# Kernel tuning notes

Hardware: AMD Instinct MI355X
Metric: run time of the kernel (lower is better)

## Reference

```python
"""Hybrid bidirectional encoder trunk with Hymba-style parallel head groups.

Per layer: RMSNorm -> one combined input projection whose columns are split between
(A) grouped-query attention (per-head RMS-normalised q/k, 2-D axial rotary positions,
bidirectional, swept over 128-query blocks) and (B) a bidirectional order-2 Hyena
operator (width-3 centred short convolutions, two-sided implicit long filters applied
via zero-padded FFT). Each mixer output is RMS-normalised with its own gain,
concatenated over head groups and mapped by one output projection; residual add.
Then RMSNorm -> squared-ReLU MLP -> residual add. One final RMSNorm.

Inputs : x (BATCH, SEQ, D_MODEL) float32, plus per-layer parameters (leading DEPTH axis).
Output : (BATCH, SEQ, D_MODEL)
"""
import math
import jax, jax.numpy as jnp
from jax import lax

D_MODEL = 1024
BATCH = 2
SEQ = 8192
DEPTH = 1

D_MIX = D_MODEL
HEAD_DIM = 64
ATT_WIDTH = D_MIX // 2
N_Q_HEADS = ATT_WIDTH // HEAD_DIM
N_KV_HEADS = 2
Q_WIDTH = N_Q_HEADS * HEAD_DIM
KV_WIDTH = N_KV_HEADS * HEAD_DIM
HY_WIDTH = D_MIX - ATT_WIDTH
HY_ORDER = 2
IN_PROJ_WIDTH = Q_WIDTH + 2 * KV_WIDTH + (HY_ORDER + 1) * HY_WIDTH
D_FF = 4 * D_MODEL

GRID_W = 64
Q_BLOCK = 128
ROPE_THETA = 10000.0

SHORT_CONV = 3
FILTER_EMB = 33
FILTER_HIDDEN = 64
N_DIRS = 2
N_FILT = HY_ORDER * N_DIRS * HY_WIDTH
SHORT_DECAY_PCT = 0.3
LONG_DECAY_PCT = 1.5
DECAY_TARGET = 1e-2

EPS = 1e-6


def rms_norm(x, g):
    xf = x.astype(jnp.float32)
    y = xf * lax.rsqrt(jnp.mean(xf * xf, axis=-1, keepdims=True) + EPS)
    return (y * g.astype(jnp.float32)).astype(x.dtype)


def axial_rope_tables(seq_len):
    rows = seq_len // GRID_W
    row = jnp.repeat(jnp.arange(rows, dtype=jnp.float32), GRID_W)
    col = jnp.tile(jnp.arange(GRID_W, dtype=jnp.float32), rows)
    half = HEAD_DIM // 2
    inv_freq = ROPE_THETA ** (-jnp.arange(0, half, 2, dtype=jnp.float32) / half)
    ang_r = row[:, None] * inv_freq[None, :]
    ang_c = col[:, None] * inv_freq[None, :]
    return (jnp.cos(ang_r), jnp.sin(ang_r), jnp.cos(ang_c), jnp.sin(ang_c))


def _rotate(x, cos, sin):
    x1, x2 = jnp.split(x, 2, axis=-1)
    cos = cos[None, :, None, :]
    sin = sin[None, :, None, :]
    return jnp.concatenate([x1 * cos - x2 * sin, x2 * cos + x1 * sin], axis=-1)


def apply_axial_rope(x, cos_r, sin_r, cos_c, sin_c):
    xf = x.astype(jnp.float32)
    half = HEAD_DIM // 2
    out = jnp.concatenate([_rotate(xf[..., :half], cos_r, sin_r),
                           _rotate(xf[..., half:], cos_c, sin_c)], axis=-1)
    return out.astype(x.dtype)


def block_attention(q, k, v):
    b, seq_len = q.shape[0], q.shape[1]
    n_blocks = seq_len // Q_BLOCK
    group = N_Q_HEADS // N_KV_HEADS
    scale = HEAD_DIM ** -0.5
    qb = q.reshape(b, n_blocks, Q_BLOCK, N_KV_HEADS, group, HEAD_DIM).transpose(1, 0, 2, 3, 4, 5)

    def one_block(q_blk):
        s = jnp.einsum('bqkgd,bskd->bkgqs', q_blk, k, preferred_element_type=jnp.float32) * scale
        p = jax.nn.softmax(s, axis=-1).astype(v.dtype)
        return jnp.einsum('bkgqs,bskd->bqkgd', p, v)

    o = lax.map(one_block, qb)
    return o.transpose(1, 0, 2, 3, 4, 5).reshape(b, seq_len, Q_WIDTH)


def short_conv(u, w, bias):
    c = u.shape[-1]
    y = lax.conv_general_dilated(u, w[:, None, :], window_strides=(1,), padding=[(1, 1)],
                                 dimension_numbers=('NWC', 'WIO', 'NWC'), feature_group_count=c)
    return y + bias


def hyena_filters_freq(seq_len, w1, b1, w2, b2, w3, b3, w4, freq, deltas):
    f32 = jnp.float32
    w1, b1, w2, b2, w3, b3, w4, freq, deltas = [a.astype(f32) for a in (w1, b1, w2, b2, w3, b3, w4, freq, deltas)]
    t = jnp.linspace(0.0, 1.0, seq_len, dtype=f32)[:, None]
    bands = (FILTER_EMB - 1) // 2
    w_ang = 2.0 * math.pi * jnp.arange(seq_len, dtype=f32) / seq_len
    band_f = jnp.linspace(1e-4, bands - 1, bands, dtype=f32)
    ang = w_ang[:, None] * band_f[None, :]
    z = jnp.concatenate([t, jnp.cos(ang), -jnp.sin(ang)], axis=-1)
    h = jnp.sin(freq * (z @ w1 + b1))
    h = jnp.sin(freq * (h @ w2 + b2))
    h = jnp.sin(freq * (h @ w3 + b3))
    h = h @ w4
    h = h * jnp.exp(-t * jnp.abs(deltas)[None, :])
    h = h.reshape(seq_len, HY_ORDER, N_DIRS, HY_WIDTH)
    fwd = h[:, :, 0]
    bwd = h[:, :, 1]
    taps = jnp.concatenate([fwd, jnp.zeros((1, HY_ORDER, HY_WIDTH), f32), bwd[:0:-1]], axis=0)
    taps = taps / jnp.sum(jnp.abs(taps), axis=0, keepdims=True)
    return jnp.fft.rfft(taps, axis=0)


def fft_long_conv(z, taps_f):
    seq_len = z.shape[1]
    zf = jnp.fft.rfft(z.astype(jnp.float32), n=2 * seq_len, axis=1)
    return jnp.fft.irfft(zf * taps_f[None], n=2 * seq_len, axis=1)[:, :seq_len]


def hyena_mixer(u, conv_w, conv_b, w1, b1, w2, b2, w3, b3, w4, freq, deltas, skip_d):
    seq_len = u.shape[1]
    uc = short_conv(u, conv_w, conv_b)
    v, x1, x2 = jnp.split(uc, HY_ORDER + 1, axis=-1)
    taps_f = hyena_filters_freq(seq_len, w1, b1, w2, b2, w3, b3, w4, freq, deltas)
    zz = v.astype(jnp.float32)
    gates = (x1, x2)
    for n in range(HY_ORDER):
        conv = fft_long_conv(zz, taps_f[:, n]) + skip_d[n].astype(jnp.float32) * zz
        zz = gates[n].astype(jnp.float32) * conv
    return zz.astype(u.dtype)


def setup_inputs(seed: int = 0) -> dict:
    key = jax.random.key(seed)
    ks = jax.random.split(key, 24)
    f32 = jnp.float32

    def nrm(k, shape, scale):
        return jax.random.normal(k, shape, f32) * scale

    def gain(k, shape):
        return 1.0 + 0.02 * jax.random.normal(k, shape, f32)

    min_decay = math.log(DECAY_TARGET) / LONG_DECAY_PCT
    max_decay = math.log(DECAY_TARGET) / SHORT_DECAY_PCT
    base = jnp.tile(jnp.linspace(min_decay, max_decay, HY_WIDTH, dtype=f32), HY_ORDER * N_DIRS)

    return {
        'x': jax.random.normal(ks[0], (BATCH, SEQ, D_MODEL), f32),
        'norm1_g': gain(ks[1], (DEPTH, D_MODEL)),
        'w_in': nrm(ks[2], (DEPTH, D_MODEL, IN_PROJ_WIDTH), D_MODEL ** -0.5),
        'q_norm_g': gain(ks[3], (DEPTH, HEAD_DIM)),
        'k_norm_g': gain(ks[4], (DEPTH, HEAD_DIM)),
        'hy_conv_w': nrm(ks[5], (DEPTH, SHORT_CONV, (HY_ORDER + 1) * HY_WIDTH), SHORT_CONV ** -0.5),
        'hy_conv_b': nrm(ks[6], (DEPTH, (HY_ORDER + 1) * HY_WIDTH), 0.02),
        'filt_w1': nrm(ks[7], (DEPTH, FILTER_EMB, FILTER_HIDDEN), FILTER_EMB ** -0.5),
        'filt_b1': nrm(ks[8], (DEPTH, FILTER_HIDDEN), 0.02),
        'filt_w2': nrm(ks[9], (DEPTH, FILTER_HIDDEN, FILTER_HIDDEN), FILTER_HIDDEN ** -0.5),
        'filt_b2': nrm(ks[10], (DEPTH, FILTER_HIDDEN), 0.02),
        'filt_w3': nrm(ks[11], (DEPTH, FILTER_HIDDEN, FILTER_HIDDEN), FILTER_HIDDEN ** -0.5),
        'filt_b3': nrm(ks[12], (DEPTH, FILTER_HIDDEN), 0.02),
        'filt_w4': nrm(ks[13], (DEPTH, FILTER_HIDDEN, N_FILT), FILTER_HIDDEN ** -0.5),
        'filt_freq': gain(ks[14], (DEPTH, FILTER_HIDDEN)),
        'filt_deltas': base[None, :] + 0.05 * jax.random.normal(ks[15], (DEPTH, N_FILT), f32),
        'hy_skip_d': nrm(ks[16], (DEPTH, HY_ORDER, HY_WIDTH), 0.1),
        'attn_out_g': gain(ks[17], (DEPTH, ATT_WIDTH)),
        'hy_out_g': gain(ks[18], (DEPTH, HY_WIDTH)),
        'w_out': nrm(ks[19], (DEPTH, D_MIX, D_MODEL), D_MIX ** -0.5),
        'norm2_g': gain(ks[20], (DEPTH, D_MODEL)),
        'w_mlp_in': nrm(ks[21], (DEPTH, D_MODEL, D_FF), D_MODEL ** -0.5),
        'w_mlp_out': nrm(ks[22], (DEPTH, D_FF, D_MODEL), D_FF ** -0.5),
        'final_g': gain(ks[23], (D_MODEL,)),
    }


def reference(x, norm1_g, w_in, q_norm_g, k_norm_g, hy_conv_w, hy_conv_b,
              filt_w1, filt_b1, filt_w2, filt_b2, filt_w3, filt_b3, filt_w4,
              filt_freq, filt_deltas, hy_skip_d, attn_out_g, hy_out_g, w_out,
              norm2_g, w_mlp_in, w_mlp_out, final_g):
    b, seq_len = x.shape[0], x.shape[1]
    cos_r, sin_r, cos_c, sin_c = axial_rope_tables(seq_len)
    h = x
    for i in range(DEPTH):
        a = rms_norm(h, norm1_g[i])
        proj = a @ w_in[i]
        q, k, v, u = jnp.split(proj, [Q_WIDTH, Q_WIDTH + KV_WIDTH, Q_WIDTH + 2 * KV_WIDTH], axis=-1)
        q = rms_norm(q.reshape(b, seq_len, N_Q_HEADS, HEAD_DIM), q_norm_g[i])
        k = rms_norm(k.reshape(b, seq_len, N_KV_HEADS, HEAD_DIM), k_norm_g[i])
        v = v.reshape(b, seq_len, N_KV_HEADS, HEAD_DIM)
        q = apply_axial_rope(q, cos_r, sin_r, cos_c, sin_c)
        k = apply_axial_rope(k, cos_r, sin_r, cos_c, sin_c)
        att = block_attention(q, k, v)
        hy = hyena_mixer(u, hy_conv_w[i], hy_conv_b[i], filt_w1[i], filt_b1[i], filt_w2[i],
                         filt_b2[i], filt_w3[i], filt_b3[i], filt_w4[i], filt_freq[i],
                         filt_deltas[i], hy_skip_d[i])
        mix = jnp.concatenate([rms_norm(att, attn_out_g[i]), rms_norm(hy, hy_out_g[i])], axis=-1)
        h = h + mix @ w_out[i]
        m = rms_norm(h, norm2_g[i])
        h = h + jnp.square(jax.nn.relu(m @ w_mlp_in[i])) @ w_mlp_out[i]
    return rms_norm(h, final_g)
```

## Files before the change

kernel.hip:

```cpp
#include <hip/hip_runtime.h>
#include <cstdio>
#include <cstdint>
namespace pg8 {
#define PG8_LAS __attribute__((address_space(3)))
typedef unsigned short bf16_t;
typedef short bf16x8 __attribute__((ext_vector_type(8)));
typedef float f32x4 __attribute__((ext_vector_type(4)));
typedef unsigned u32x4 __attribute__((ext_vector_type(4)));
constexpr int BM = 256, BK = 64, HALF = 128, HTB = HALF * BK * 2  , STAGE_BYTES = 8 * HTB, NXCD = 8, WGM = 8;

__host__ __device__ __forceinline__ int lds_byte(int r, int c) { const int st = (r >> 4) * 2 + (c >> 5), rr = r & 15, cc = c & 31, ob = rr * 64 + cc * 2; return st * 1024 + (ob ^ (((ob >> 9) & 1) << 5)); }
__host__ __device__ __forceinline__ void stage_rc(int b, int& R, int& C) { const int st = b / 1024, sb = b % 1024, swz = sb ^ (((sb >> 9) & 1) << 5); R = (st >> 1) * 16 + swz / 64; C = (st & 1) * 32 + (swz % 64) / 2; }
__host__ __device__ __forceinline__ int perm32(int rho) { const int n = rho >> 4, i = rho & 15; return 8 * (i >> 2) + 4 * n + (i & 3); }

struct Unit { int pm, pn; };
struct Gemm { const bf16_t* A; const bf16_t* Bt; int M, N, K; };

struct StaticOrder {
    int nM, nN, nwg, G, c;
    __host__ __device__ void init(int M, int N, int G_, int c_) { nM = M / BM; nN = N / BM; nwg = nM * nN; G = G_; c = c_; }
    __host__ __device__ bool next(int i, Unit& u) const {
        const long L = (long)i * G + c; if (L >= nwg) return false;
        int wgid = (int)L; { const int q = nwg / NXCD, r = nwg % NXCD, xcd = wgid % NXCD, off = wgid / NXCD; wgid = (xcd < r ? xcd * (q + 1) : r * (q + 1) + (xcd - r) * q) + off; }
        const int nig = WGM * nN, gid = wgid / nig, fm = gid * WGM, gsz = (nM - fm) < WGM ? (nM - fm) : WGM;
        u.pm = fm + ((wgid % nig) % gsz); u.pn = (wgid % nig) / gsz; return true;
    }
    __device__ __forceinline__ void a_ready(const Unit&) const {}
    __device__ __forceinline__ void done(const Unit&) const {}
};

__device__ __forceinline__ unsigned cvt_pk_bf16(float lo, float hi) { unsigned r; asm volatile("v_cvt_pk_bf16_f32 %0, %1, %2" : "=v"(r) : "v"(lo), "v"(hi)); return r; }
typedef float f32x2 __attribute__((ext_vector_type(2)));
__device__ __forceinline__ f32x2 gelu_pk(f32x2 v) {
    const f32x2 av = __builtin_elementwise_abs(v), d = av * 0.2316418882f + 1.0f;
    f32x2 t; t.x = __builtin_amdgcn_rcpf(d.x); t.y = __builtin_amdgcn_rcpf(d.y);
    f32x2 q = t * 0.5307027145f + (-0.7265760135f); q = q * t + 0.7107068705f; q = q * t + (-0.142248368f); q = q * t + 0.127414796f; q = q * t;
    const f32x2 s = (v * v) * (-0.72134752044f);
    f32x2 e; e.x = __builtin_amdgcn_exp2f(s.x); e.y = __builtin_amdgcn_exp2f(s.y);
    const f32x2 m = v * (q * e), r = v - m;
    f32x2 o; o.x = v.x < 0.f ? m.x : r.x; o.y = v.y < 0.f ? m.y : r.y; return o;
}

template <int ACT  > struct EpiBf16 {
    static constexpr bool PERM = true, AFTER_DRAIN = false; static_assert(ACT == 0 || ACT == 2, "EpiBf16: ACT is 0 (none) or 2 (squared relu)");
    bf16_t* O; int ldc; const float* bias; int split_cols; size_t split_stride; float scale0;
    __device__ __forceinline__ void operator()(const f32x4 (&acc)[2][2][4][2], const Unit& u, int wr, int wc, int fr, int fq) const {
        const int row0 = u.pm * BM + wr * 64 + fr; int colt = u.pn * BM; bf16_t* base = O;
        float sc = 1.f; if (split_cols) { const int t = colt / split_cols; base += (size_t)t * split_stride; colt -= t * split_cols; if (t == 0) sc = scale0; }
        const int col0 = colt + wc * 32 + 8 * fq, bcol0 = u.pn * BM + wc * 32 + 8 * fq;
        f32x4 bv[2][2];
#pragma unroll
        for (int bj = 0; bj < 2; ++bj)
#pragma unroll
            for (int n = 0; n < 2; ++n) bv[bj][n] = bias ? *(const f32x4*)(bias + bcol0 + bj * HALF + 4 * n) : (f32x4){0.f, 0.f, 0.f, 0.f};
#pragma unroll
        for (int ai = 0; ai < 2; ++ai)
#pragma unroll
            for (int m = 0; m < 4; ++m) { bf16_t* rowp = base + (size_t)(row0 + ai * HALF + m * 16) * ldc + col0;
#pragma unroll
                for (int bj = 0; bj < 2; ++bj) { f32x4 v0 = acc[ai][bj][m][0] + bv[bj][0], v1 = acc[ai][bj][m][1] + bv[bj][1];
                    if (ACT == 2) { v0 = __builtin_elementwise_max(v0, (f32x4){0.f, 0.f, 0.f, 0.f}); v1 = __builtin_elementwise_max(v1, (f32x4){0.f, 0.f, 0.f, 0.f}); v0 = v0 * v0; v1 = v1 * v1; }
                    v0 = v0 * sc; v1 = v1 * sc; u32x4 w; w.x = cvt_pk_bf16(v0[0], v0[1]); w.y = cvt_pk_bf16(v0[2], v0[3]); w.z = cvt_pk_bf16(v1[0], v1[1]); w.w = cvt_pk_bf16(v1[2], v1[3]);
                    *(u32x4*)(rowp + bj * HALF) = w; } }
    }
};

struct EpiResF32 {
    static constexpr bool PERM = false, AFTER_DRAIN = false;
    const float* base; float* out; int ldc;
    __device__ __forceinline__ void operator()(const f32x4 (&acc)[2][2][4][2], const Unit& u, int wr, int wc, int fr, int fq) const {
        const int row0 = u.pm * BM + wr * 64 + fr, col0 = u.pn * BM + wc * 32 + 4 * fq;
#pragma unroll
        for (int ai = 0; ai < 2; ++ai)
#pragma unroll
            for (int m = 0; m < 4; ++m) { const size_t off = (size_t)(row0 + ai * HALF + m * 16) * ldc + col0;
#pragma unroll
                for (int bj = 0; bj < 2; ++bj)
#pragma unroll
                    for (int n = 0; n < 2; ++n) { const size_t o = off + bj * HALF + n * 16; const f32x4 bs = *(const f32x4*)(base + o); *(f32x4*)(out + o) = bs + acc[ai][bj][m][n]; } }
    }
};
struct EpiInProj {
    static constexpr bool PERM = false, AFTER_DRAIN = false;
    bf16_t* Q; bf16_t* Kb; bf16_t* Vb; float* UT; const float* gq; const float* gk; float qscale;
    __device__ __forceinline__ void operator()(const f32x4 (&acc)[2][2][4][2], const Unit& u, int wr, int wc, int fr, int fq_) const {
        int fq = fq_; const int row0 = u.pm * BM + wr * 64 + fr;
        if (u.pn >= 3) {
            const int b = (u.pm * BM) >> 13; const int chb = (u.pn - 3) * 256 + wc * 32 + 4 * fq;
#pragma unroll
            for (int ai = 0; ai < 2; ++ai)
#pragma unroll
                for (int m = 0; m < 4; ++m) { const int t = (row0 + ai * HALF + m * 16) & 8191;
#pragma unroll
                    for (int bj = 0; bj < 2; ++bj)
#pragma unroll
                        for (int n = 0; n < 2; ++n) { float* p = UT + ((size_t)(b * 1536 + chb + bj * HALF + n * 16) * 8192 + t); const f32x4 v = acc[ai][bj][m][n];
                            p[0] = v[0]; p[8192] = v[1]; p[2 * 8192] = v[2]; p[3 * 8192] = v[3]; } }
            return;
        }
        asm volatile("" : "+v"(fq));
        const bool isv = (u.pn == 2 && wc >= 2), isq = (u.pn < 2);
        bf16_t* dst; int pitch, head;
        if (isq) { dst = Q; pitch = 512; head = u.pn * 4 + wc; } else if (!isv) { dst = Kb; pitch = 128; head = wc; } else { dst = Vb; pitch = 128; head = wc - 2; }
        const float* g = isq ? gq : gk;
        f32x4 gv[2][2]; float ifr[4];
#pragma unroll
        for (int bj = 0; bj < 2; ++bj)
#pragma unroll
            for (int n = 0; n < 2; ++n) gv[bj][n] = *(const f32x4*)(g + 32 * bj + 16 * n + 4 * fq);
#pragma unroll
        for (int e = 0; e < 4; ++e) ifr[e] = exp2f(-(float)(4 * fq + e) * (13.287712379549449f / 16.0f)) * 0.15915494309189535f;
        const float sc = isq ? qscale : 1.0f;
#pragma unroll
        for (int ai = 0; ai < 2; ++ai)
#pragma unroll
            for (int m = 0; m < 4; ++m) {
                const int row = row0 + ai * HALF + m * 16; const int t = row & 8191;
                f32x4 v[2][2];
#pragma unroll
                for (int bj = 0; bj < 2; ++bj)
#pragma unroll
                    for (int n = 0; n < 2; ++n) v[bj][n] = acc[ai][bj][m][n];
                if (!isv) {
                    float ss = 0.f;
#pragma unroll
                    for (int bj = 0; bj < 2; ++bj)
#pragma unroll
                        for (int n = 0; n < 2; ++n) { const f32x4 x = v[bj][n]; ss += (x[0] * x[0] + x[1] * x[1]) + (x[2] * x[2] + x[3] * x[3]); }
                    ss += __shfl_xor(ss, 16); ss += __shfl_xor(ss, 32);
                    const float rstd = 1.0f / sqrtf(ss * (1.0f / 64.0f) + 1e-6f);
#pragma unroll
                    for (int bj = 0; bj < 2; ++bj) {
                        const float pos = (float)(bj == 0 ? (t >> 6) : (t & 63));
                        const f32x4 x1 = v[bj][0] * rstd * gv[bj][0], x2 = v[bj][1] * rstd * gv[bj][1];
                        f32x4 o1, o2;
#pragma unroll
                        for (int e = 0; e < 4; ++e) { float a = pos * ifr[e]; a = a - floorf(a); const float cs = __builtin_amdgcn_cosf(a), sn = __builtin_amdgcn_sinf(a);
                            o1[e] = (x1[e] * cs - x2[e] * sn) * sc; o2[e] = (x2[e] * cs + x1[e] * sn) * sc; }
                        v[bj][0] = o1; v[bj][1] = o2;
                    }
                }
                bf16_t* rp = dst + (size_t)row * pitch + head * 64 + 4 * fq;
#pragma unroll
                for (int bj = 0; bj < 2; ++bj)
#pragma unroll
                    for (int n = 0; n < 2; ++n) { const f32x4 x = v[bj][n]; typedef unsigned u32x2v __attribute__((ext_vector_type(2))); u32x2v w; w.x = cvt_pk_bf16(x[0], x[1]); w.y = cvt_pk_bf16(x[2], x[3]);
                        *(u32x2v*)(rp + 32 * bj + 16 * n) = w; }
                __builtin_amdgcn_sched_barrier(0);
            }
    }
};

template <class Epi, class Sched, bool ALIGN_EPI = false, bool SP2 = false>
__device__ __forceinline__ void gemm_phase(PG8_LAS unsigned char* lds, const Gemm g, const Sched& S, const Epi& E) {
    int tid_ = threadIdx.x; asm volatile("" : "+v"(tid_));
    const int tid = tid_, wid = __builtin_amdgcn_readfirstlane(tid >> 6), lane = tid & 63, wr = wid >> 2, wc = wid & 3, fr = lane & 15, fq = lane >> 4;
    const int K = g.K, nt = K / BK;
    unsigned voffA[2], voffB[2];
#pragma unroll
    for (int i = 0; i < 2; ++i) { int R, C; stage_rc(tid * 16 + i * 8192, R, C); const int Rb = Epi::PERM ? ((R & ~31) + perm32(R & 31)) : R;
        voffA[i] = (unsigned)(R * K + C) * 2u; voffB[i] = (unsigned)(Rb * K + C) * 2u; }
    const size_t kstep = (size_t)(BK * 2);
    const size_t hstep = (size_t)HALF * K * 2;
    const size_t tstep = 2 * hstep;
    const unsigned ldsw = (unsigned)wid * 1024u;
    const int aoff = lds_byte(wr * 64 + fr, fq * 8), boff = lds_byte(wc * 32 + fr, fq * 8);
#define PG8_SA(b, h) (((b) * 2 + (h)) * HTB)
#define PG8_SB(b, h) ((4 + (b) * 2 + (h)) * HTB)
#define PG8_STAGE(bufoff, gbase, voff) do { _Pragma("unroll") for (int _i = 0; _i < 2; ++_i) \
        __builtin_amdgcn_global_load_lds((const unsigned*)((const char*)(gbase) + (voff)[_i]), (PG8_LAS unsigned*)(lds + (bufoff) + ldsw + _i * 8192), 16, 0, 0); } while (0)
#define PG8_LDA(dst, b, h) do { _Pragma("unroll") for (int m = 0; m < 4; ++m) _Pragma("unroll") for (int k = 0; k < 2; ++k) dst[m][k] = *(const PG8_LAS bf16x8*)(lds + PG8_SA(b, h) + aoff + m * 2048 + k * 1024); } while (0)
#define PG8_LDB(dst, b, h) do { _Pragma("unroll") for (int n = 0; n < 2; ++n) _Pragma("unroll") for (int k = 0; k < 2; ++k) dst[n][k] = *(const PG8_LAS bf16x8*)(lds + PG8_SB(b, h) + boff + n * 2048 + k * 1024); } while (0)
#define PG8_MMA(ai, bj, At, Bt) do { __builtin_amdgcn_s_setprio(1); _Pragma("unroll") for (int m = 0; m < 4; ++m) _Pragma("unroll") for (int n = 0; n < 2; ++n) _Pragma("unroll") for (int k = 0; k < 2; ++k) \
        acc[ai][bj][m][n] = __builtin_amdgcn_mfma_f32_16x16x32_bf16(Bt[n][k], At[m][k], acc[ai][bj][m][n], 0, 0, 0); __builtin_amdgcn_s_setprio(0); } while (0)
#define PG8_WAIT_V(n) asm volatile("s_waitcnt vmcnt(" #n ")" ::: "memory")
#define PG8_WAIT_L(n) asm volatile("s_waitcnt lgkmcnt(" #n ")" ::: "memory")
#define PG8_BAR __builtin_amdgcn_s_barrier()
#define PG8_SCHED __builtin_amdgcn_sched_barrier(0)
    Unit cur, nxt; int ui = 0;
    if (!S.next(0, cur)) return;
    f32x4 acc[2][2][4][2];
#pragma unroll
    for (int a = 0; a < 2; ++a)
#pragma unroll
        for (int b = 0; b < 2; ++b)
#pragma unroll
            for (int m = 0; m < 4; ++m)
#pragma unroll
                for (int n = 0; n < 2; ++n) acc[a][b][m][n] = (f32x4){0.f, 0.f, 0.f, 0.f};
    bf16x8 At[4][2], B0[2][2], B1[2][2];
    const char* cA = (const char*)g.A + (size_t)cur.pm * tstep; const char* cB = (const char*)g.Bt + (size_t)cur.pn * tstep;
    S.a_ready(cur);
    if constexpr (SP2) {
        PG8_STAGE(PG8_SB(0, 0), cB, voffB); PG8_STAGE(PG8_SB(0, 1), cB + hstep, voffB); PG8_STAGE(PG8_SA(0, 0), cA, voffA); PG8_STAGE(PG8_SA(0, 1), cA + hstep, voffA);
        if (wr == 1) PG8_BAR;
        PG8_WAIT_V(2); PG8_BAR;
        PG8_STAGE(PG8_SB(1, 0), cB + kstep, voffB); PG8_STAGE(PG8_SA(1, 0), cA + kstep, voffA); PG8_STAGE(PG8_SB(1, 1), cB + hstep + kstep, voffB);
        PG8_WAIT_V(6); PG8_BAR;
    } else {
        PG8_STAGE(PG8_SB(0, 0), cB, voffB); PG8_STAGE(PG8_SA(0, 0), cA, voffA); PG8_STAGE(PG8_SB(0, 1), cB + hstep, voffB); PG8_STAGE(PG8_SA(0, 1), cA + hstep, voffA);
        if (wr == 1) PG8_BAR;
        PG8_WAIT_V(4); PG8_BAR;
        PG8_STAGE(PG8_SB(1, 0), cB + kstep, voffB); PG8_STAGE(PG8_SA(1, 0), cA + kstep, voffA); PG8_STAGE(PG8_SB(1, 1), cB + hstep + kstep, voffB);
        PG8_WAIT_V(6); PG8_BAR;
    }
    for (;;) {
        const bool has_next = S.next(ui + 1, nxt);
        const char* nA = has_next ? (const char*)g.A + (size_t)nxt.pm * tstep : cA; const char* nB = has_next ? (const char*)g.Bt + (size_t)nxt.pn * tstep : cB;
        for (int t = 0; t < nt; t += 2) {
            const bool last = (t == nt - 2);
            const char* a1 = cA + (size_t)(t + 1) * kstep;
            const char* a2 = last ? nA : cA + (size_t)(t + 2) * kstep; const char* b2 = last ? nB : cB + (size_t)(t + 2) * kstep;
            const char* a3 = a2 + kstep; const char* b3 = b2 + kstep;
            if (last && has_next) S.a_ready(nxt);
            if constexpr (SP2) {
            PG8_LDB(B0, 0, 0); PG8_LDB(B1, 0, 1); PG8_SCHED; PG8_LDA(At, 0, 0); PG8_STAGE(PG8_SA(1, 1), a1 + hstep, voffA);
            PG8_WAIT_V(8); PG8_WAIT_L(0); PG8_BAR; PG8_MMA(0, 0, At, B0); PG8_MMA(0, 1, At, B1); PG8_BAR; PG8_SCHED;
            PG8_LDA(At, 0, 1); PG8_STAGE(PG8_SB(0, 0), b2, voffB); PG8_STAGE(PG8_SB(0, 1), b2 + hstep, voffB); PG8_STAGE(PG8_SA(0, 0), a2, voffA);
            PG8_WAIT_V(8); PG8_WAIT_L(0); PG8_BAR; PG8_MMA(1, 0, At, B0); PG8_MMA(1, 1, At, B1); PG8_BAR; PG8_SCHED;
            PG8_LDB(B0, 1, 0); PG8_LDB(B1, 1, 1); PG8_SCHED; PG8_LDA(At, 1, 0); PG8_STAGE(PG8_SA(0, 1), a2 + hstep, voffA);
            PG8_WAIT_V(8); PG8_WAIT_L(0); PG8_BAR; PG8_MMA(0, 0, At, B0); PG8_MMA(0, 1, At, B1); PG8_BAR; PG8_SCHED;
            PG8_LDA(At, 1, 1); PG8_STAGE(PG8_SB(1, 0), b3, voffB); PG8_STAGE(PG8_SB(1, 1), b3 + hstep, voffB); PG8_STAGE(PG8_SA(1, 0), a3, voffA);
            PG8_WAIT_V(8); PG8_WAIT_L(0); PG8_BAR; PG8_MMA(1, 0, At, B0); PG8_MMA(1, 1, At, B1); PG8_BAR; PG8_SCHED;
            } else {
            PG8_LDB(B0, 0, 0); PG8_SCHED; PG8_LDA(At, 0, 0); PG8_STAGE(PG8_SA(1, 1), a1 + hstep, voffA);
            PG8_WAIT_L(8); PG8_BAR; PG8_WAIT_L(0); PG8_MMA(0, 0, At, B0); PG8_BAR; PG8_SCHED;
            PG8_LDB(B1, 0, 1); PG8_STAGE(PG8_SB(0, 0), b2, voffB);
            PG8_BAR; PG8_WAIT_L(0); PG8_MMA(0, 1, At, B1); PG8_BAR;
            PG8_LDA(At, 0, 1); PG8_STAGE(PG8_SA(0, 0), a2, voffA);
            PG8_BAR; PG8_WAIT_L(0); PG8_MMA(1, 0, At, B0); PG8_BAR; PG8_SCHED;
            PG8_STAGE(PG8_SB(0, 1), b2 + hstep, voffB);
            PG8_WAIT_V(6); PG8_BAR; PG8_MMA(1, 1, At, B1); PG8_BAR;
            PG8_LDB(B0, 1, 0); PG8_SCHED; PG8_LDA(At, 1, 0); PG8_STAGE(PG8_SA(0, 1), a2 + hstep, voffA);
            PG8_WAIT_L(8); PG8_BAR; PG8_WAIT_L(0); PG8_MMA(0, 0, At, B0); PG8_BAR; PG8_SCHED;
            PG8_LDB(B1, 1, 1); PG8_STAGE(PG8_SB(1, 0), b3, voffB);
            PG8_BAR; PG8_WAIT_L(0); PG8_MMA(0, 1, At, B1); PG8_BAR;
            PG8_LDA(At, 1, 1); PG8_STAGE(PG8_SA(1, 0), a3, voffA);
            PG8_BAR; PG8_WAIT_L(0); PG8_MMA(1, 0, At, B0); PG8_BAR; PG8_SCHED;
            PG8_STAGE(PG8_SB(1, 1), b3 + hstep, voffB);
            PG8_WAIT_V(6); PG8_BAR; PG8_MMA(1, 1, At, B1); PG8_BAR;
            }
        }
        if constexpr (ALIGN_EPI) { if (wr == 0) PG8_BAR; }
        if constexpr (!Epi::AFTER_DRAIN) { E(acc, cur, wr, wc, fr, fq); S.done(cur); }
        if (!has_next) break;
#pragma unroll
        for (int a = 0; a < 2; ++a)
#pragma unroll
            for (int b = 0; b < 2; ++b)
#pragma unroll
                for (int m = 0; m < 4; ++m)
#pragma unroll
                    for (int n = 0; n < 2; ++n) acc[a][b][m][n] = (f32x4){0.f, 0.f, 0.f, 0.f};
        cur = nxt; cA = nA; cB = nB; ++ui;
        if constexpr (ALIGN_EPI) { if (wr == 1) PG8_BAR; }
    }
    PG8_WAIT_V(0);
    if constexpr (!ALIGN_EPI) { if (wr == 0) PG8_BAR; }
    PG8_BAR;
    if constexpr (Epi::AFTER_DRAIN) { E.fused(acc, cur, wr, wc, fr, fq, lds, wid, lane); S.done(cur); }
#undef PG8_SA
#undef PG8_SB
#undef PG8_STAGE
#undef PG8_LDA
#undef PG8_LDB
#undef PG8_MMA
#undef PG8_WAIT_V
#undef PG8_WAIT_L
#undef PG8_BAR
#undef PG8_SCHED
}
}

#ifndef PG8_SP2
#define PG8_SP2 true
#endif
#ifndef PG8_ALIGN
#define PG8_ALIGN true
#endif
#include <hip/hip_bf16.h>
#include <cmath>
namespace attn_body {
using bf16=__hip_bfloat16;
using bf16x8=__attribute__((ext_vector_type(8)))short;
using s16x4=__attribute__((ext_vector_type(4)))short;
using f32x16=__attribute__((ext_vector_type(16)))float;
using u32x4=__attribute__((ext_vector_type(4)))unsigned;
constexpr int BATCH=2,NHEAD=8,SEQ=8192,D=64,QP=512,KP=128,OP=512;
constexpr int NW=8,QBLK=32,QB=QBLK*NW,KVBLK=64,NQB=SEQ/QB;
constexpr int ATTN_UNIT_ROWS=QB;
__device__ __forceinline__ int crow(int r,int hi){return (r&3)+8*(r>>2)+4*hi;}
#define SBAR() __builtin_amdgcn_sched_barrier(0)
__device__ __forceinline__ void cmask(f32x16&p0,f32x16&p1,int jb,int qrel,int hi){
  const float NEG=-INFINITY; int kb=64*jb+4*hi;
  #pragma unroll
  for(int r=0;r<16;++r){int kv=kb+(r&3)+8*(r>>2); if(kv>qrel)p0[r]=NEG; if(kv+32>qrel)p1[r]=NEG;}
}

constexpr int NSLOT=3, SLOTB=8192;
constexpr int LDS_K=0, LDS_V=NSLOT*SLOTB, LDS_WS=2*NSLOT*SLOTB, LDS_OST=LDS_WS+NW*64*4, LDS_BYTES=LDS_OST+NW*4096;
constexpr float C2=0.125f*1.4426950408889634f;
__device__ __forceinline__ void glds16(const void*gsrc,unsigned lds_dst){unsigned keep;
  asm volatile("s_mov_b32 %0, m0\n\ts_mov_b32 m0, %2\n\ts_nop 0\n\tglobal_load_lds_dwordx4 %1, off\n\ts_mov_b32 m0, %0":"=&s"(keep):"v"(gsrc),"s"(lds_dst):"memory");}
__device__ __forceinline__ float max3f(float a,float b,float c){float r;asm("v_max3_f32 %0, %1, %2, %3":"=v"(r):"v"(a),"v"(b),"v"(c));return r;}
__device__ __forceinline__ float max2f(float a,float b){float r;asm("v_max_f32_e32 %0, %1, %2":"=v"(r):"v"(a),"v"(b));return r;}
__device__ __forceinline__ float fadd_s(float a,float b){float r;asm("v_add_f32_e32 %0, %1, %2":"=v"(r):"v"(a),"v"(b));return r;}
__device__ __forceinline__ float fsub_s(float a,float b){float r;asm("v_sub_f32_e32 %0, %1, %2":"=v"(r):"v"(a),"v"(b));return r;}
typedef float f32x2_t __attribute__((ext_vector_type(2))); typedef __bf16 bf16x2_t __attribute__((ext_vector_type(2)));
__device__ __forceinline__ unsigned cvtpk_s(float lo,float hi){f32x2_t v={lo,hi};bf16x2_t b=__builtin_convertvector(v,bf16x2_t);return __builtin_bit_cast(unsigned,b);}
#define WAIT_BAR(N) asm volatile("s_waitcnt vmcnt(" #N ") lgkmcnt(0)\n\ts_barrier":::"memory")

__device__ __forceinline__ void qkt(f32x16&p0,f32x16&p1,const char*Kslot,const bf16x8*qr,const f32x16&negm,int r32,int hi){
  const char*kb=Kslot+hi*1024+r32*16;
  #pragma unroll
  for(int d0=0;d0<4;++d0){
    const bf16x8 b0=*reinterpret_cast<const bf16x8*>(kb+d0*2048);
    const bf16x8 b1=*reinterpret_cast<const bf16x8*>(kb+d0*2048+512);
    if(d0==0){p0=__builtin_amdgcn_mfma_f32_32x32x16_bf16(b0,qr[0],negm,0,0,0);p1=__builtin_amdgcn_mfma_f32_32x32x16_bf16(b1,qr[0],negm,0,0,0);}
    else{p0=__builtin_amdgcn_mfma_f32_32x32x16_bf16(b0,qr[d0],p0,0,0,0);p1=__builtin_amdgcn_mfma_f32_32x32x16_bf16(b1,qr[d0],p1,0,0,0);}}
}
typedef __attribute__((address_space(3))) const char* lds_cptr;
typedef short v4i16_t __attribute__((ext_vector_type(4)));
__device__ __forceinline__ void kload8(bf16x8*kf,lds_cptr kp){
  kf[0]=*(const __attribute__((address_space(3))) bf16x8*)(kp);      kf[1]=*(const __attribute__((address_space(3))) bf16x8*)(kp+512);
  kf[2]=*(const __attribute__((address_space(3))) bf16x8*)(kp+2048); kf[3]=*(const __attribute__((address_space(3))) bf16x8*)(kp+2560);
  kf[4]=*(const __attribute__((address_space(3))) bf16x8*)(kp+4096); kf[5]=*(const __attribute__((address_space(3))) bf16x8*)(kp+4608);
  kf[6]=*(const __attribute__((address_space(3))) bf16x8*)(kp+6144); kf[7]=*(const __attribute__((address_space(3))) bf16x8*)(kp+6656);
}
__device__ __forceinline__ void kload2(bf16x8*kf,lds_cptr kp,int j){ kf[2*j]=*(const __attribute__((address_space(3))) bf16x8*)(kp+j*2048); kf[2*j+1]=*(const __attribute__((address_space(3))) bf16x8*)(kp+j*2048+512); }
__device__ __forceinline__ s16x4 vtr(lds_cptr p){ return __builtin_bit_cast(s16x4,__builtin_amdgcn_ds_read_tr16_b64_v4i16((__attribute__((address_space(3))) v4i16_t*)p)); }
__device__ __forceinline__ float rowmax(const f32x16&p0,const f32x16&p1){
  float a=max3f(p0[0],p0[1],p1[0]),b=max3f(p0[2],p0[3],p1[1]);a=max3f(a,p1[2],p1[3]);
  #pragma unroll
  for(int r=4;r<16;r+=4){a=max3f(a,p0[r],p0[r+1]);b=max3f(b,p0[r+2],p0[r+3]);a=max3f(a,p1[r],p1[r+1]);b=max3f(b,p1[r+2],p1[r+3]);}
  const float m=max2f(a,b);
  auto rr=__builtin_amdgcn_permlane32_swap(__float_as_uint(m),__float_as_uint(m),false,false);
  return max2f(__uint_as_float(rr[0]),__uint_as_float(rr[1]));
}
__device__ __forceinline__ void pv(f32x16*o,int vb,bf16x8 pa0,bf16x8 pa1,bf16x8 pa2,bf16x8 pa3){
  #pragma unroll
  for(int d0=0;d0<2;++d0){s16x4 lo[4],hi[4];
    #pragma unroll
    for(int ks=0;ks<4;++ks){
      asm volatile("ds_read_b64_tr_b16 %0,%1 offset:%c2":"=&v"(lo[ks]):"v"(vb),"i"(d0*4096+ks*1024):"memory");
      asm volatile("ds_read_b64_tr_b16 %0,%1 offset:%c2":"=&v"(hi[ks]):"v"(vb),"i"(d0*4096+ks*1024+512):"memory");}
    asm volatile("s_waitcnt lgkmcnt(0)":::"memory");SBAR();
    #define PK(k) (bf16x8){lo[k][0],lo[k][1],lo[k][2],lo[k][3],hi[k][0],hi[k][1],hi[k][2],hi[k][3]}
    o[d0]=__builtin_amdgcn_mfma_f32_32x32x16_bf16(pa0,PK(0),o[d0],0,0,0);
    o[d0]=__builtin_amdgcn_mfma_f32_32x32x16_bf16(pa1,PK(1),o[d0],0,0,0);
    o[d0]=__builtin_amdgcn_mfma_f32_32x32x16_bf16(pa2,PK(2),o[d0],0,0,0);
    o[d0]=__builtin_amdgcn_mfma_f32_32x32x16_bf16(pa3,PK(3),o[d0],0,0,0);
    #undef PK
  }
}

#ifndef ATTN_STORE16
#define ATTN_STORE16(p,v) (*(u32x4*)(p)=(v))
#endif
template<int THRL> __device__ __forceinline__ void attn_unit(int b,int h,int qb,const bf16*Q,const bf16*__restrict__ K,const bf16*__restrict__ V,bf16*O,char*shm){
  int tid_=threadIdx.x; asm volatile("":"+v"(tid_)); const int tid=tid_,lane=tid&63,r32=lane&31,hi=lane>>5; const int wid=__builtin_amdgcn_readfirstlane(tid>>6);
  const long rowbase=(long)b*SEQ; const int q0=qb*QB;
  const bf16*Qw=Q+(rowbase+q0+wid*QBLK)*QP+h*D;
  const bf16*Kh=K+rowbase*KP+(h>>2)*D,*Vh=V+rowbase*KP+(h>>2)*D;
  const unsigned lds0=(unsigned)(uintptr_t)shm;
  float*wsf=(float*)(shm+LDS_WS)+wid*64;
  const bf16*ksrc=Kh+(long)lane*KP+wid*8;
  const bf16*vsrc=Vh+(long)(16*(wid&3)+(lane>>2))*KP+(wid>>2)*32+(lane&3)*8;
  const unsigned kdst=lds0+LDS_K+wid*1024, vdst=lds0+LDS_V+wid*1024;
  #define DMA_K(t,slot) glds16(ksrc+(long)(t)*KVBLK*KP,(unsigned)__builtin_amdgcn_readfirstlane(kdst+(slot)))
  #define DMA_V(t,slot) glds16(vsrc+(long)(t)*KVBLK*KP,(unsigned)__builtin_amdgcn_readfirstlane(vdst+(slot)))
  const int vb0=(int)(lds0+LDS_V)+((lane>>4)&1)*32+(lane&3)*8+(4*hi+((lane&15)>>2))*64;
  const char*Kbase=shm+LDS_K; bf16x8 kf[8];
  const lds_cptr shm3=(lds_cptr)shm; const lds_cptr kp0=shm3+LDS_K+hi*1024+r32*16; const lds_cptr vp0=shm3+LDS_V+((lane>>4)&1)*32+(lane&3)*8+(4*hi+((lane&15)>>2))*64;
  const int NT=SEQ/KVBLK;
  DMA_K(0,0);DMA_V(0,0);DMA_K(1,SLOTB);
  bf16x8 qr[4];
  #pragma unroll
  for(int d0=0;d0<4;++d0)qr[d0]=*reinterpret_cast<const bf16x8*>(&Qw[(long)r32*QP+d0*16+hi*8]);
  float mhat=0.f,l_reg=0.f;f32x16 o[2];o[0]=f32x16{};o[1]=f32x16{};f32x16 negm=f32x16{};asm volatile("":"+v"(negm));
  const int qrel=wid*QBLK+r32;
  #define CMASK(P0,P1,t) do{}while(0)
  bool resc=false;
  #define START(P0,P1) do{ const float rm=rowmax(P0,P1); resc=false; \
    { const float dl=rm; mhat=fadd_s(mhat,dl); \
      _Pragma("unroll") for(int r=0;r<16;++r){P0[r]=fsub_s(P0[r],dl);P1[r]=fsub_s(P1[r],dl);} \
      _Pragma("unroll") for(int r=0;r<16;++r)negm[r]=-mhat; asm volatile("":"+v"(negm)); } \
    _Pragma("unroll") for(int r=0;r<16;++r)P0[r]=__builtin_amdgcn_exp2f(P0[r]); }while(0)
  #define RESC() do{ if(resc){ asm volatile("s_waitcnt lgkmcnt(0)":::"memory"); \
      _Pragma("unroll") for(int d_=0;d_<2;++d_) _Pragma("unroll") for(int r=0;r<16;++r)o[d_][r]*=wsf[crow(r,hi)]; } }while(0)
  f32x16 pA0,pA1,pB0,pB1;
  int sl_prev=0,sl_cur=0,sl_next=SLOTB;
  #define ROT() do{sl_prev=sl_cur;sl_cur=sl_next;sl_next=(sl_next==(NSLOT-1)*SLOTB)?0:sl_next+SLOTB;}while(0)
  DMA_K(2,2*SLOTB);
  WAIT_BAR(3);
  qkt(pA0,pA1,Kbase,qr,negm,r32,hi);asm volatile("s_nop 15\n\ts_nop 7":"+v"(pA0),"+v"(pA1));CMASK(pA0,pA1,0);
  START(pA0,pA1);
  _Pragma("unroll") for(int r=0;r<16;++r)pA1[r]=__builtin_amdgcn_exp2f(pA1[r]);
  WAIT_BAR(0);
  DMA_K(3,0);DMA_V(1,SLOTB);
  ROT();
  kload8(kf,kp0+sl_cur);
  WAIT_BAR(2);
  s16x4 vlo[8],vhi[8]; u32x4 pw0,pw1,pw2,pw3;
  #define PKW(P,B) cvtpk_s(P[B],P[B+1])
  #define PAF(k) __builtin_bit_cast(bf16x8,pw##k)
  #define VFR(i) (bf16x8){vlo[i][0],vlo[i][1],vlo[i][2],vlo[i][3],vhi[i][0],vhi[i][1],vhi[i][2],vhi[i][3]}
  #define PIN(x) asm volatile("":"+v"(x))
  #define MX3(a,b,c) __builtin_fmaxf(__builtin_fmaxf((a),(b)),(c))
  #define GAPA(MF,A0,A1,A2,A3,W0,W1,PW) do{ MF; sacc+=A0; sacc+=A1; sacc+=A2; sacc+=A3; PIN(sacc); W0; W1; PIN(PW); SBAR(); }while(0)
  #define EX(v) __builtin_amdgcn_exp2f(v)
  #define GAPB(MF,X,B) do{ MF; X[B]=EX(X[B]); X[B+1]=EX(X[B+1]); X[B+2]=EX(X[B+2]); X[B+3]=EX(X[B+3]); PIN(X); SBAR(); }while(0)
  #define VRD(i) do{ vlo[i]=vtr(vp_+(((i)>>2)*4096+((i)&3)*1024)); vhi[i]=vtr(vp_+(((i)>>2)*4096+((i)&3)*1024+512)); }while(0)
  #define KRD(G,j) do{ if(G){ kload2(kf,kp0+sl_next,j); SBAR(); } }while(0)
  #define STEP(C0,C1,P0,P1,t,GK,GV,GL) do{ SBAR(); \
    const lds_cptr vp_=vp0+sl_prev; \
    VRD(0); SBAR(); float sacc=(P0[0]+P0[1]); \
    GAPA(C0=__builtin_amdgcn_mfma_f32_32x32x16_bf16(kf[0],qr[0],negm,0,0,0), P0[2],P0[3],P0[4],P0[5],     pw0[0]=PKW(P0,0), pw0[1]=PKW(P0,2), pw0); \
    VRD(4); SBAR(); GAPA(C1=__builtin_amdgcn_mfma_f32_32x32x16_bf16(kf[1],qr[0],negm,0,0,0), P0[6],P0[7],P0[8],P0[9],     pw0[2]=PKW(P0,4), pw0[3]=PKW(P0,6), pw0); \
    VRD(1); SBAR(); GAPA(C0=__builtin_amdgcn_mfma_f32_32x32x16_bf16(kf[2],qr[1],C0,0,0,0),   P0[10],P0[11],P0[12],P0[13], pw1[0]=PKW(P0,8), pw1[1]=PKW(P0,10), pw1); \
    VRD(5); SBAR(); GAPA(C1=__builtin_amdgcn_mfma_f32_32x32x16_bf16(kf[3],qr[1],C1,0,0,0),   P0[14],P0[15],P1[0],P1[1],   pw1[2]=PKW(P0,12),pw1[3]=PKW(P0,14), pw1); \
    VRD(2); SBAR(); GAPA(C0=__builtin_amdgcn_mfma_f32_32x32x16_bf16(kf[4],qr[2],C0,0,0,0),   P1[2],P1[3],P1[4],P1[5],     pw2[0]=PKW(P1,0), pw2[1]=PKW(P1,2), pw2); \
    VRD(6); SBAR(); GAPA(C1=__builtin_amdgcn_mfma_f32_32x32x16_bf16(kf[5],qr[2],C1,0,0,0),   P1[6],P1[7],P1[8],P1[9],     pw2[2]=PKW(P1,4), pw2[3]=PKW(P1,6), pw2); \
    VRD(3); SBAR(); GAPA(C0=__builtin_amdgcn_mfma_f32_32x32x16_bf16(kf[6],qr[3],C0,0,0,0),   P1[10],P1[11],P1[12],P1[13], pw3[0]=PKW(P1,8), pw3[1]=PKW(P1,10), pw3); \
    VRD(7); SBAR(); GAPA(C1=__builtin_amdgcn_mfma_f32_32x32x16_bf16(kf[7],qr[3],C1,0,0,0),   P1[14],P1[15],0.f,0.f,       pw3[2]=PKW(P1,12),pw3[3]=PKW(P1,14), pw3); \
    l_reg+=sacc; \
    if(GK){DMA_K((t)+3,sl_cur);} if(GV){DMA_V((t)+1,sl_next);} \
    CMASK(C0,C1,t); \
    { float a=MX3(C0[0],C0[1],C1[0]),b=MX3(C0[2],C0[3],C1[1]); a=MX3(a,C1[2],C1[3]); \
      _Pragma("unroll") for(int r=4;r<16;r+=4){a=MX3(a,C0[r],C0[r+1]);b=MX3(b,C0[r+2],C0[r+3]);a=MX3(a,C1[r],C1[r+1]);b=MX3(b,C1[r+2],C1[r+3]);} \
      float rm=__builtin_fmaxf(a,b); { auto rr=__builtin_amdgcn_permlane32_swap(__float_as_uint(rm),__float_as_uint(rm),false,false); rm=__builtin_fmaxf(__uint_as_float(rr[0]),__uint_as_float(rr[1])); } \
      resc=false; \
      if(__builtin_expect(__any(rm>(float)THRL),0)){ const float dl=__builtin_fmaxf(rm,0.f); mhat+=dl; \
        _Pragma("unroll") for(int r=0;r<16;++r){C0[r]-=dl;C1[r]-=dl;} \
        _Pragma("unroll") for(int r=0;r<16;++r)negm[r]=-mhat; asm volatile("":"+v"(negm)); \
        const float f=__builtin_amdgcn_exp2f(-dl); l_reg*=f; if(hi==0)wsf[r32]=f; resc=true; } } \
    SBAR(); \
    GAPB(o[0]=__builtin_amdgcn_mfma_f32_32x32x16_bf16(PAF(0),VFR(0),o[0],0,0,0), C0,0); \
    GAPB(o[1]=__builtin_amdgcn_mfma_f32_32x32x16_bf16(PAF(0),VFR(4),o[1],0,0,0), C0,4); \
    KRD(GL,0); GAPB(o[0]=__builtin_amdgcn_mfma_f32_32x32x16_bf16(PAF(1),VFR(1),o[0],0,0,0), C0,8); \
    KRD(GL,1); GAPB(o[1]=__builtin_amdgcn_mfma_f32_32x32x16_bf16(PAF(1),VFR(5),o[1],0,0,0), C0,12); \
    KRD(GL,2); GAPB(o[0]=__builtin_amdgcn_mfma_f32_32x32x16_bf16(PAF(2),VFR(2),o[0],0,0,0), C1,0); \
    KRD(GL,3); GAPB(o[1]=__builtin_amdgcn_mfma_f32_32x32x16_bf16(PAF(2),VFR(6),o[1],0,0,0), C1,4); \
    GAPB(o[0]=__builtin_amdgcn_mfma_f32_32x32x16_bf16(PAF(3),VFR(3),o[0],0,0,0), C1,8); \
    GAPB(o[1]=__builtin_amdgcn_mfma_f32_32x32x16_bf16(PAF(3),VFR(7),o[1],0,0,0), C1,12); \
    }while(0)
  int t=1;
  #undef CMASK
  #define CMASK(P0,P1,t) do{}while(0)
  for(;t+5<NT;t+=2){
    STEP(pB0,pB1,pA0,pA1,t,true,true,true);     WAIT_BAR(2); RESC(); ROT();
    STEP(pA0,pA1,pB0,pB1,t+1,true,true,true);   WAIT_BAR(2); RESC(); ROT();
  }
  #undef CMASK
  #define CMASK(P0,P1,t) do{}while(0)
  #define ENDW(tt) do{ if((tt)+3<NT){WAIT_BAR(2);} else if((tt)+2<NT){WAIT_BAR(1);} else {WAIT_BAR(0);} }while(0)
  for(;t+1<NT;t+=2){
    STEP(pB0,pB1,pA0,pA1,t,(t+3<NT),(t+1<NT),(t+1<NT));       ENDW(t);   RESC(); ROT();
    STEP(pA0,pA1,pB0,pB1,t+1,(t+4<NT),(t+2<NT),(t+2<NT));     ENDW(t+1); RESC(); ROT();
  }
  STEP(pB0,pB1,pA0,pA1,NT-1,false,false,false); RESC();
  { float sacc=pB0[0]+pB0[1]; _Pragma("unroll") for(int r=2;r<16;++r)sacc+=pB0[r]; _Pragma("unroll") for(int r=0;r<16;++r)sacc+=pB1[r]; l_reg+=sacc;
    pw0=(u32x4){PKW(pB0,0),PKW(pB0,2),PKW(pB0,4),PKW(pB0,6)};pw1=(u32x4){PKW(pB0,8),PKW(pB0,10),PKW(pB0,12),PKW(pB0,14)};pw2=(u32x4){PKW(pB1,0),PKW(pB1,2),PKW(pB1,4),PKW(pB1,6)};pw3=(u32x4){PKW(pB1,8),PKW(pB1,10),PKW(pB1,12),PKW(pB1,14)};
    SBAR(); pv(o,vb0+sl_cur,PAF(0),PAF(1),PAF(2),PAF(3)); }
  #undef PKW
  #undef PAF
  #undef VFR
  #undef PIN
  #undef MX3
  #undef GAPA
  #undef GAPB
  #undef EX
  #undef VRD
  #undef KRD
  #undef STEP
  #undef ENDW
  {auto rr=__builtin_amdgcn_permlane32_swap(__float_as_uint(l_reg),__float_as_uint(l_reg),false,false);l_reg=__uint_as_float(rr[0])+__uint_as_float(rr[1]);}
  if(hi==0)wsf[32+r32]=l_reg;asm volatile("s_waitcnt lgkmcnt(0)":::"memory");
  float rli[16];
  #pragma unroll
  for(int r=0;r<16;++r)rli[r]=__builtin_amdgcn_rcpf(wsf[32+crow(r,hi)]);
  bf16*Ow=O+(rowbase+q0+wid*QBLK)*OP+h*D;
  { bf16*stg=(bf16*)(shm+LDS_OST)+wid*2048;
    #pragma unroll
    for(int r=0;r<16;++r){const int orow=crow(r,hi);
      #pragma unroll
      for(int d0=0;d0<2;++d0)stg[orow*64+d0*32+r32]=__float2bfloat16(o[d0][r]*rli[r]);}
    asm volatile("s_waitcnt lgkmcnt(0)":::"memory");
    #pragma unroll
    for(int i=0;i<4;++i){const int row=i*8+(lane>>3),ch=lane&7; const u32x4 v=*(const u32x4*)(stg+row*64+ch*8); ATTN_STORE16(Ow+(long)row*OP+ch*8,v);} }
  asm volatile("s_waitcnt lgkmcnt(0)\n\ts_barrier":::"memory");
  #undef DMA_K
  #undef DMA_V
  #undef CMASK
  #undef START
  #undef RESC
  #undef ROT
}
constexpr int ATTN_LDS_BYTES=LDS_BYTES;
struct AttnTensors { const bf16* Q; const bf16* K; const bf16* V; bf16* O; };
struct AttnUnit { int bh; int qb; };
struct StaticOrder {
  int vcu,G;
  __device__ __forceinline__ explicit StaticOrder(int grid,int block):vcu((grid%8==0)?(block%8)*(grid/8)+block/8:block),G(grid){}
  __device__ __forceinline__ bool next(int i,AttnUnit&u)const{ const int U=i*G+vcu; if(U>=BATCH*NHEAD*NQB)return false; u.bh=U>>5; u.qb=U&31; return true; }
  __device__ __forceinline__ void a_ready(const AttnUnit&)const{}
  __device__ __forceinline__ void done(const AttnUnit&)const{}
};
template<class Sched,int THRL=8> __device__ __forceinline__ void attn_phase(char*lds,const AttnTensors&T,const Sched&S){
  AttnUnit u;
  for(int i=0;S.next(i,u);++i){ S.a_ready(u); attn_unit<THRL>(u.bh/NHEAD,u.bh%NHEAD,u.qb,T.Q,T.K,T.V,T.O,lds); S.done(u); }
}
#undef SBAR
#undef WAIT_BAR
}
#include <hip/hip_cooperative_groups.h>
namespace cg = cooperative_groups;
constexpr int NWAVES = 8;
constexpr int BATCH = 2, T = 8192, D = 1024, FF = 4096, NPROJ = 2304, HYW = 512, UW = 1536, NFILT = 2048;
constexpr int M = BATCH * T;
constexpr float EPS = 1e-6f;
constexpr size_t MiB = 1u << 20;
constexpr size_t WS_WIN = 2 * MiB, WS_WO = 8 * MiB, WS_W1 = 10 * MiB, WS_W2 = 18 * MiB;
constexpr size_t WS_HID = 26 * MiB;
constexpr size_t WS_Q = 32 * MiB, WS_K = 48 * MiB, WS_V = 52 * MiB, WS_O = 56 * MiB;
constexpr size_t WS_UT = 72 * MiB;
constexpr size_t WS_HT = 168 * MiB;
constexpr size_t WS_XN = 200 * MiB;
constexpr size_t WS_FF = 32 * MiB;
constexpr size_t WS_END = 232 * MiB;
constexpr int RING_OFF = 0, RING_BYTES = 131072, MISC_OFF = RING_BYTES, LDS_BYTES = 147456, MISC2_OFF = LDS_BYTES - 64;

#define GAS __attribute__((address_space(1)))
#define LAS __attribute__((address_space(3)))
typedef unsigned short bf16;
typedef unsigned v4u __attribute__((ext_vector_type(4)));
typedef float f32x4 __attribute__((ext_vector_type(4)));
typedef float f32x2 __attribute__((ext_vector_type(2)));
#define LDS_WAIT() asm volatile("s_waitcnt lgkmcnt(0)" ::: "memory")
__device__ __forceinline__ unsigned f2bf(float f) { unsigned u = __builtin_bit_cast(unsigned, f); return (u + 0x7fffu + ((u >> 16) & 1u)) >> 16; }
__device__ __forceinline__ unsigned pk2(float lo, float hi) { return f2bf(lo) | (f2bf(hi) << 16); }
__device__ __forceinline__ float bf2f(unsigned short h) { return __builtin_bit_cast(float, (unsigned)h << 16); }

struct Frame {
    LAS unsigned char* lds;
    int tid, lane, wave, vcu, G;
    float* out; unsigned char* ws;
};
__device__ __forceinline__ const float* kin(int i) {
    const __attribute__((address_space(4))) char* kp = (const __attribute__((address_space(4))) char*)__builtin_amdgcn_kernarg_segment_ptr();
    asm volatile("" : "+s"(kp));
    return *(const float* const __attribute__((address_space(4)))*)(kp + 8 * i);
}
__device__ __forceinline__ float wave_sum(float v) {
#pragma unroll
    for (int o = 1; o < 64; o <<= 1) v += __shfl_xor(v, o);
    return v;
}
__device__ __forceinline__ float block_sum(float v, LAS float* red, int wave, int lane) {
    v = wave_sum(v); __syncthreads(); if (lane == 0) red[wave] = v; __syncthreads();
    float s = 0.f;
#pragma unroll
    for (int i = 0; i < NWAVES; ++i) s += red[i];
    return s;
}
__device__ __forceinline__ void p0_transpose_item(const float* W, int K, int N, bf16* WT, const float* gA, const float* gB, int split, bool perm, LAS float* scr, int item, int lane) {
    const int nblk = N / 32, kb = item / nblk, nb = item % nblk, k0 = 64 * kb, n0 = 32 * nb;
#pragma unroll 8
    for (int i = 0; i < 32; ++i) { const int kk = 2 * i + (lane >> 5), k = k0 + kk; const float g = gA ? (k < split ? gA[k] : gB[k - split]) : 1.0f;
        scr[kk * 33 + (lane & 31)] = W[(size_t)k * N + n0 + (lane & 31)] * g; }
    LDS_WAIT(); asm volatile("" ::: "memory");
    int r0 = n0;
    if (perm && n0 < 768) { const int a = n0 & 255; r0 = (n0 & ~255) + 128 * ((a >> 5) & 1) + 32 * (a >> 6); }
    const int c = lane & 7;
#pragma unroll
    for (int j = 0; j < 4; ++j) { const int n = (lane >> 3) + 8 * j; const LAS float* s = scr + (8 * c) * 33 + n;
        v4u o; o.x = pk2(s[0 * 33], s[1 * 33]); o.y = pk2(s[2 * 33], s[3 * 33]); o.z = pk2(s[4 * 33], s[5 * 33]); o.w = pk2(s[6 * 33], s[7 * 33]);
        *(GAS v4u*)(WT + (size_t)(r0 + n) * K + k0 + 8 * c) = o; }
    LDS_WAIT(); asm volatile("" ::: "memory");
}
__device__ __forceinline__ void rms_row_to_bf16(int lane, const float* xrow, bf16* orow) {
    const GAS f32x4* xr = (const GAS f32x4*)xrow + lane;
    f32x4 v[4]; float s = 0.f;
#pragma unroll
    for (int j = 0; j < 4; ++j) { v[j] = xr[64 * j]; s += (v[j].x * v[j].x + v[j].y * v[j].y) + (v[j].z * v[j].z + v[j].w * v[j].w); }
    const float rstd = 1.f / sqrtf(wave_sum(s) * (1.f / D) + EPS);
    GAS unsigned long long* o8 = (GAS unsigned long long*)orow + lane;
#pragma unroll
    for (int j = 0; j < 4; ++j) o8[64 * j] = (unsigned long long)pk2(v[j].x * rstd, v[j].y * rstd) | ((unsigned long long)pk2(v[j].z * rstd, v[j].w * rstd) << 32);
}
__device__ __forceinline__ float my_red(float x, float& sgn) { const float k = rintf(x * 0.3183098861837907f); float y = fmaf(-k, 3.14159274101257324f, x); y = fmaf(-k, -8.74227765734758577e-8f, y); sgn = ((int)k & 1) ? -1.f : 1.f; return y; }
__device__ __forceinline__ float my_sin(float x) { float sg; const float y = my_red(x, sg), q = y * y;
    float p = 1.6059043836821613e-10f; p = fmaf(p, q, -2.5052108385441720e-8f); p = fmaf(p, q, 2.7557319223985893e-6f); p = fmaf(p, q, -1.9841269841269841e-4f); p = fmaf(p, q, 8.3333333333333333e-3f); p = fmaf(p, q, -1.6666666666666666e-1f);
    return sg * fmaf(y * q, p, y); }
__device__ __forceinline__ float my_cos(float x) { float sg; const float y = my_red(x, sg), q = y * y;
    float p = -1.1470745597729725e-11f; p = fmaf(p, q, 2.0876756987868099e-9f); p = fmaf(p, q, -2.7557319223985888e-7f); p = fmaf(p, q, 2.4801587301587302e-5f); p = fmaf(p, q, -1.3888888888888889e-3f); p = fmaf(p, q, 4.1666666666666664e-2f); p = fmaf(p, q, -0.5f);
    return sg * fmaf(q, p, 1.0f); }
__device__ __forceinline__ void p0_prologue(Frame& F) {
    LAS float* scr = (LAS float*)(F.lds + F.wave * 16384);
    const int gw = F.vcu * NWAVES + F.wave, NGW = F.G * NWAVES;
    bf16* Win_t = (bf16*)(F.ws + WS_WIN); bf16* Wo_t = (bf16*)(F.ws + WS_WO); bf16* W1_t = (bf16*)(F.ws + WS_W1); bf16* W2_t = (bf16*)(F.ws + WS_W2);
    constexpr int I_IN = (D / 64) * (NPROJ / 32), I_O = (D / 64) * (D / 32), I_1 = (D / 64) * (FF / 32), I_2 = (FF / 64) * (D / 32);
    constexpr int NITEMS = I_IN + I_O + I_1 + I_2;
#pragma unroll 1
    for (int it = gw; it < NITEMS; it += NGW) {
        int r = it;
        if (r < I_IN) { p0_transpose_item(kin(2), D, NPROJ, Win_t, kin(1), kin(1), D, true, scr, r, F.lane); continue; } r -= I_IN;
        if (r < I_O) { p0_transpose_item(kin(19), D, D, Wo_t, kin(17), kin(18), 512, false, scr, r, F.lane); continue; } r -= I_O;
        if (r < I_1) { p0_transpose_item(kin(21), D, FF, W1_t, kin(20), kin(20), D, false, scr, r, F.lane); continue; } r -= I_1;
        p0_transpose_item(kin(22), FF, D, W2_t, nullptr, nullptr, 0, false, scr, r, F.lane);
    }
    bf16* XN = (bf16*)(F.ws + WS_XN);
    for (int m = gw; m < M; m += NGW) rms_row_to_bf16(F.lane, kin(0) + (size_t)m * D, XN + (size_t)m * D);
    __syncthreads();
    LAS float* zs = (LAS float*)F.lds;
    LAS float* ha = zs + 32 * 34;
    LAS float* hb = ha + 32 * 64;
    const float* w1 = kin(7); const float* b1 = kin(8); const float* w2 = kin(9); const float* b2 = kin(10); const float* w3 = kin(11); const float* b3 = kin(12); const float* fq = kin(14);
    float* hid = (float*)(F.ws + WS_HID);
    const int pl = F.tid >> 6, j = F.tid & 63;
    for (int pb = blockIdx.x; pb < T / 32; pb += F.G) {
#pragma unroll 1
        for (int idx = F.tid; idx < 32 * 33; idx += 512) { const int p = idx / 33, f = idx % 33, pos = pb * 32 + p; float z;
            if (f == 0) z = (float)pos * (1.0f / (float)(T - 1));
            else { const int k = (f - 1) & 15; const float band = 1e-4f + (float)k * ((15.0f - 1e-4f) / 15.0f); const float ang = (6.283185307179586f * (float)pos / (float)T) * band; z = (f <= 16) ? my_cos(ang) : -my_sin(ang); }
            zs[p * 34 + f] = z; }
        __syncthreads();
        const float fj = fq[j];
#pragma unroll 1
        for (int i = 0; i < 4; ++i) { const int p = pl * 4 + i; float a = b1[j];
#pragma unroll 4
            for (int k = 0; k < 33; ++k) a += zs[p * 34 + k] * w1[k * 64 + j];
            ha[p * 64 + j] = my_sin(fj * a); }
        __syncthreads();
#pragma unroll 1
        for (int i = 0; i < 4; ++i) { const int p = pl * 4 + i; float a = b2[j];
#pragma unroll 4
            for (int k = 0; k < 64; ++k) a += ha[p * 64 + k] * w2[k * 64 + j];
            hb[p * 64 + j] = my_sin(fj * a); }
        __syncthreads();
        f32x4 o;
#pragma unroll
        for (int i = 0; i < 4; ++i) { const int p = pl * 4 + i; float a = b3[j];
#pragma unroll 4
            for (int k = 0; k < 64; ++k) a += hb[p * 64 + k] * w3[k * 64 + j];
            o[i] = my_sin(fj * a); }
        *(f32x4*)(hid + (size_t)j * T + pb * 32 + pl * 4) = o;
        __syncthreads();
    }
}
__device__ __forceinline__ float sconv(const float* U, int t, float w0, float w1, float w2, float bias) {
    const float um = t > 0 ? U[t - 1] : 0.f, u0 = U[t], up = t < T - 1 ? U[t + 1] : 0.f; return w0 * um + w1 * u0 + w2 * up + bias;
}
__device__ __forceinline__ float hy_taps(Frame& F, int n, int c, LAS float* TP, LAS float* red) {
    const float* hid = (const float*)(F.ws + WS_HID); const float* w4 = kin(13); const float* dl = kin(15);
    const int cf = (n * 2 + 0) * HYW + c, cb = (n * 2 + 1) * HYW + c;
    const float df = fabsf(dl[cf]), db = fabsf(dl[cb]);
    float s = 0.f;
#pragma unroll 1
    for (int i = 0; i < 4; ++i) { const int t4 = 4 * (F.tid + 512 * i);
        f32x4 af = {0.f, 0.f, 0.f, 0.f}, ab = {0.f, 0.f, 0.f, 0.f};
#pragma unroll 4
        for (int j = 0; j < 64; ++j) { const f32x4 h4 = *(const f32x4*)(hid + (size_t)j * T + t4); af += h4 * w4[j * NFILT + cf]; ab += h4 * w4[j * NFILT + cb]; }
#pragma unroll
        for (int e = 0; e < 4; ++e) { const int t = t4 + e; const float tl = (float)t * (1.0f / (float)(T - 1));
            const float vf = af[e] * expf(-tl * df), vb = ab[e] * expf(-tl * db);
            TP[t] = vf; TP[T + t] = vb; s += fabsf(vf) + (t >= 1 ? fabsf(vb) : 0.f); } }
    const float tot = block_sum(s, red, F.wave, F.lane);
    return 1.0f / tot;
}
__device__ __forceinline__ void hy_unit_naive(Frame& F, int c) {
    LAS float* TP = (LAS float*)F.lds; LAS f32x2* Z2 = (LAS f32x2*)(F.lds + 65536); LAS float* red = (LAS float*)(F.lds + MISC_OFF + 1024);
    const float* UT = (const float*)(F.ws + WS_UT); float* HT = (float*)(F.ws + WS_HT);
    const float* cw = kin(5); const float* cbias = kin(6); const float* skip = kin(16);
#pragma unroll 1
    for (int n = 0; n < 2; ++n) {
        __syncthreads();
        const float inv = hy_taps(F, n, c, TP, red);
        const int chz = c, chg = (n + 1) * HYW + c;
        const float z0 = cw[chz], z1 = cw[UW + chz], z2 = cw[2 * UW + chz], zb = cbias[chz];
        const float g0 = cw[chg], g1 = cw[UW + chg], g2 = cw[2 * UW + chg], gb = cbias[chg];
        const float dn = skip[n * HYW + c];
#pragma unroll 1
        for (int i = 0; i < 16; ++i) { const int t = F.tid + 512 * i; f32x2 z;
            if (n == 0) { z.x = sconv(UT + (size_t)(0 * UW + chz) * T, t, z0, z1, z2, zb); z.y = sconv(UT + (size_t)(1 * UW + chz) * T, t, z0, z1, z2, zb); }
            else { z.x = HT[(size_t)(0 * HYW + c) * T + t]; z.y = HT[(size_t)(1 * HYW + c) * T + t]; }
            Z2[t] = z; }
        __syncthreads();
#pragma unroll 1
        for (int i = 0; i < 16; ++i) { const int t = F.tid + 512 * i; float a0 = 0.f, a1 = 0.f;
#pragma unroll 4
            for (int s = 0; s <= t; ++s) { const float w = TP[t - s]; const f32x2 z = Z2[s]; a0 += w * z.x; a1 += w * z.y; }
#pragma unroll 4
            for (int s = t + 1; s < T; ++s) { const float w = TP[T + s - t]; const f32x2 z = Z2[s]; a0 += w * z.x; a1 += w * z.y; }
            const f32x2 zc = Z2[t];
            const float ga = sconv(UT + (size_t)(0 * UW + chg) * T, t, g0, g1, g2, gb), gbv = sconv(UT + (size_t)(1 * UW + chg) * T, t, g0, g1, g2, gb);
            HT[(size_t)(0 * HYW + c) * T + t] = ga * (a0 * inv + dn * zc.x);
            HT[(size_t)(1 * HYW + c) * T + t] = gbv * (a1 * inv + dn * zc.y); }
    }
}
constexpr int FN = 16384, XPAD_BYTES = (FN + FN / 16) * 8;
__device__ __forceinline__ int xpad(int a) { return a + ((a >> 6) << 2); }
__device__ __forceinline__ f32x2 cmul(f32x2 a, f32x2 b) { return (f32x2){a.x * b.x - a.y * b.y, a.x * b.y + a.y * b.x}; }
__device__ __forceinline__ f32x2 cmulc(f32x2 a, f32x2 b) { return (f32x2){a.x * b.x + a.y * b.y, a.y * b.x - a.x * b.y}; }
__device__ __forceinline__ f32x2 twd(float r) { return (f32x2){__builtin_amdgcn_cosf(r), -__builtin_amdgcn_sinf(r)}; }
__device__ __forceinline__ int rev4(int x) { const unsigned r = __builtin_bitreverse32((unsigned)x) >> 18; return (int)(((r & 0x1555u) << 1) | ((r >> 1) & 0x1555u)); }
template <bool INV> __device__ __forceinline__ void r4(f32x2& a0, f32x2& a1, f32x2& a2, f32x2& a3) {
    const f32x2 s02 = a0 + a2, d02 = a0 - a2, s13 = a1 + a3, d13 = a1 - a3; const f32x2 id13 = (f32x2){-d13.y, d13.x};
    a0 = s02 + s13; a2 = s02 - s13;
    if (!INV) { a1 = d02 - id13; a3 = d02 + id13; } else { a1 = d02 + id13; a3 = d02 - id13; }
}
template <int E> __device__ __forceinline__ f32x2 w16c() {
    constexpr float C1 = 0.9238795325112867f, S1 = 0.3826834323650898f, R = 0.7071067811865476f;
    if (E == 1) return (f32x2){C1, -S1}; if (E == 2) return (f32x2){R, -R}; if (E == 3) return (f32x2){S1, -C1}; if (E == 4) return (f32x2){0.f, -1.f};
    if (E == 6) return (f32x2){-R, -R}; if (E == 9) return (f32x2){-C1, S1}; return (f32x2){1.f, 0.f};
}
template <bool INV> __device__ __noinline__ void fft_pass16(LAS f32x2* X, const int n, const int tid) {
    const int q = n >> 4; const float inv_n = 1.0f / (float)n;
#pragma unroll 1
    for (int it = 0; it < 2; ++it) {
        const int id = tid + 512 * it, j = id & (q - 1), base = (id - j) * 16 + j;
        f32x2 v[16];
#pragma unroll
        for (int k = 0; k < 16; ++k) v[k] = X[xpad(base + k * q)];
        const float fj = (float)j * inv_n;
        f32x2 wa[4], wb[4];
        wa[0] = (f32x2){1.f, 0.f}; wb[0] = wa[0];
        wa[1] = twd(fj); wa[2] = twd(2.f * fj); wa[3] = twd(3.f * fj); wb[1] = twd(4.f * fj); wb[2] = twd(8.f * fj); wb[3] = twd(12.f * fj);
        if (!INV) {
#pragma unroll
            for (int q2 = 0; q2 < 4; ++q2) r4<false>(v[q2], v[4 + q2], v[8 + q2], v[12 + q2]);
            v[5] = cmul(v[5], w16c<1>()); v[6] = cmul(v[6], w16c<2>()); v[7] = cmul(v[7], w16c<3>());
            v[9] = cmul(v[9], w16c<2>()); v[10] = cmul(v[10], w16c<4>()); v[11] = cmul(v[11], w16c<6>());
            v[13] = cmul(v[13], w16c<3>()); v[14] = cmul(v[14], w16c<6>()); v[15] = cmul(v[15], w16c<9>());
#pragma unroll
            for (int m1 = 0; m1 < 4; ++m1) r4<false>(v[4 * m1], v[4 * m1 + 1], v[4 * m1 + 2], v[4 * m1 + 3]);
#pragma unroll
            for (int m1 = 0; m1 < 4; ++m1)
#pragma unroll
                for (int m2 = 0; m2 < 4; ++m2) { if (m1 == 0 && m2 == 0) continue; const f32x2 e = (m1 && m2) ? cmul(wa[m1], wb[m2]) : (m1 ? wa[m1] : wb[m2]); v[4 * m1 + m2] = cmul(v[4 * m1 + m2], e); }
        } else {
#pragma unroll
            for (int m1 = 0; m1 < 4; ++m1)
#pragma unroll
                for (int m2 = 0; m2 < 4; ++m2) { if (m1 == 0 && m2 == 0) continue; const f32x2 e = (m1 && m2) ? cmul(wa[m1], wb[m2]) : (m1 ? wa[m1] : wb[m2]); v[4 * m1 + m2] = cmulc(v[4 * m1 + m2], e); }
#pragma unroll
            for (int m1 = 0; m1 < 4; ++m1) r4<true>(v[4 * m1], v[4 * m1 + 1], v[4 * m1 + 2], v[4 * m1 + 3]);
            v[5] = cmulc(v[5], w16c<1>()); v[6] = cmulc(v[6], w16c<2>()); v[7] = cmulc(v[7], w16c<3>());
            v[9] = cmulc(v[9], w16c<2>()); v[10] = cmulc(v[10], w16c<4>()); v[11] = cmulc(v[11], w16c<6>());
            v[13] = cmulc(v[13], w16c<3>()); v[14] = cmulc(v[14], w16c<6>()); v[15] = cmulc(v[15], w16c<9>());
#pragma unroll
            for (int q2 = 0; q2 < 4; ++q2) r4<true>(v[q2], v[4 + q2], v[8 + q2], v[12 + q2]);
        }
#pragma unroll
        for (int k = 0; k < 16; ++k) X[xpad(base + k * q)] = v[k];
    }
    __syncthreads();
}
template <bool MUL> __device__ __noinline__ void fft_mid(LAS f32x2* X, const f32x2* H, const int tid) {
#pragma unroll 2
    for (int i = 0; i < 8; ++i) { const int blk = tid + 512 * i, a = xpad(4 * blk);
        const f32x4 lo = *(const LAS f32x4*)(X + a), hi = *(const LAS f32x4*)(X + a + 2);
        f32x2 v0 = (f32x2){lo.x, lo.y}, v1 = (f32x2){lo.z, lo.w}, v2 = (f32x2){hi.x, hi.y}, v3 = (f32x2){hi.z, hi.w};
        r4<false>(v0, v1, v2, v3);
        if (MUL) { const f32x4 h01 = *(const f32x4*)(H + 4 * blk), h23 = *(const f32x4*)(H + 4 * blk + 2);
            v0 = cmul(v0, (f32x2){h01.x, h01.y}); v1 = cmul(v1, (f32x2){h01.z, h01.w}); v2 = cmul(v2, (f32x2){h23.x, h23.y}); v3 = cmul(v3, (f32x2){h23.z, h23.w});
            r4<true>(v0, v1, v2, v3); }
        *(LAS f32x4*)(X + a) = (f32x4){v0.x, v0.y, v1.x, v1.y}; *(LAS f32x4*)(X + a + 2) = (f32x4){v2.x, v2.y, v3.x, v3.y}; }
    __syncthreads();
}
__device__ __forceinline__ void fft_conv(LAS f32x2* X, const f32x2* H, const int tid) {
    fft_pass16<false>(X, 16384, tid); fft_pass16<false>(X, 1024, tid); fft_pass16<false>(X, 64, tid);
    fft_mid<true>(X, H, tid);
    fft_pass16<true>(X, 64, tid); fft_pass16<true>(X, 1024, tid); fft_pass16<true>(X, 16384, tid);
}
__device__ __forceinline__ void hy_unit_fft(Frame& F, int c) {
    LAS f32x2* X = (LAS f32x2*)F.lds; LAS float* red = (LAS float*)(F.lds + XPAD_BYTES);
    const float* UT = (const float*)(F.ws + WS_UT); float* HT = (float*)(F.ws + WS_HT);
    f32x2* Hs = (f32x2*)((unsigned char*)F.out + (size_t)blockIdx.x * (2 * FN * 8));
    const int tid = F.tid;
    __syncthreads();
    float s0 = 0.f, s1 = 0.f;
    {
        const float* hid = (const float*)(F.ws + WS_HID); const float* w4 = kin(13); const float* dl = kin(15);
        const float d00 = fabsf(dl[0 * HYW + c]), d01 = fabsf(dl[1 * HYW + c]), d10 = fabsf(dl[2 * HYW + c]), d11 = fabsf(dl[3 * HYW + c]);
#pragma unroll 1
        for (int i = 0; i < 4; ++i) { const int t4 = 4 * (tid + 512 * i);
            f32x4 a00 = {0.f, 0.f, 0.f, 0.f}, a01 = a00, a10 = a00, a11 = a00;
#pragma unroll 4
            for (int j = 0; j < 64; ++j) { const f32x4 h4 = *(const f32x4*)(hid + (size_t)j * T + t4); const float* wr = w4 + j * NFILT + c;
                a00 += h4 * wr[0]; a01 += h4 * wr[HYW]; a10 += h4 * wr[2 * HYW]; a11 += h4 * wr[3 * HYW]; }
#pragma unroll
            for (int e = 0; e < 4; ++e) { const int t = t4 + e; const float tl = (float)t * (1.0f / (float)(T - 1));
                const float f0 = a00[e] * expf(-tl * d00), b0 = a01[e] * expf(-tl * d01), f1 = a10[e] * expf(-tl * d10), b1 = a11[e] * expf(-tl * d11);
                X[xpad(t)] = (f32x2){f0, f1}; s0 += fabsf(f0); s1 += fabsf(f1);
                if (t >= 1) { X[xpad(FN - t)] = (f32x2){b0, b1}; s0 += fabsf(b0); s1 += fabsf(b1); } } }
        if (tid == 0) X[xpad(T)] = (f32x2){0.f, 0.f};
    }
    s0 = block_sum(s0, red, F.wave, F.lane); s1 = block_sum(s1, red, F.wave, F.lane);
    fft_pass16<false>(X, 16384, tid); fft_pass16<false>(X, 1024, tid); fft_pass16<false>(X, 64, tid); fft_mid<false>(X, nullptr, tid);
    { const float c0 = 0.5f / (s0 * (float)FN), c1 = 0.5f / (s1 * (float)FN);
#pragma unroll 2
      for (int i = 0; i < 32; ++i) { const int p = tid + 512 * i, k = rev4(p), pp = rev4((FN - k) & (FN - 1));
          const f32x2 a = X[xpad(p)], b = X[xpad(pp)];
          Hs[p] = (f32x2){(a.x + b.x) * c0, (a.y - b.y) * c0}; Hs[FN + p] = (f32x2){(a.y + b.y) * c1, (b.x - a.x) * c1}; } }
    __syncthreads();
    const float* cw = kin(5); const float* cbias = kin(6); const float* skip = kin(16);
#pragma unroll 1
    for (int n = 0; n < 2; ++n) {
        const int chz = c, chg = (n + 1) * HYW + c;
        const float z0 = cw[chz], z1 = cw[UW + chz], z2 = cw[2 * UW + chz], zb = cbias[chz];
        const float g0 = cw[chg], g1 = cw[UW + chg], g2 = cw[2 * UW + chg], gb = cbias[chg];
        const float dn = skip[n * HYW + c];
#pragma unroll 1
        for (int i = 0; i < 16; ++i) { const int t = tid + 512 * i; f32x2 z;
            if (n == 0) { z.x = sconv(UT + (size_t)(0 * UW + chz) * T, t, z0, z1, z2, zb); z.y = sconv(UT + (size_t)(1 * UW + chz) * T, t, z0, z1, z2, zb); }
            else { z.x = HT[(size_t)(0 * HYW + c) * T + t]; z.y = HT[(size_t)(1 * HYW + c) * T + t]; }
            X[xpad(t)] = z; X[xpad(T + t)] = (f32x2){0.f, 0.f}; }
        __syncthreads();
        fft_conv(X, Hs + n * FN, tid);
#pragma unroll 1
        for (int i = 0; i < 16; ++i) { const int t = tid + 512 * i; const f32x2 y = X[xpad(t)]; f32x2 zc;
            if (n == 0) { zc.x = sconv(UT + (size_t)(0 * UW + chz) * T, t, z0, z1, z2, zb); zc.y = sconv(UT + (size_t)(1 * UW + chz) * T, t, z0, z1, z2, zb); }
            else { zc.x = HT[(size_t)(0 * HYW + c) * T + t]; zc.y = HT[(size_t)(1 * HYW + c) * T + t]; }
            const float ga = sconv(UT + (size_t)(0 * UW + chg) * T, t, g0, g1, g2, gb), gbv = sconv(UT + (size_t)(1 * UW + chg) * T, t, g0, g1, g2, gb);
            HT[(size_t)(0 * HYW + c) * T + t] = ga * (y.x + dn * zc.x);
            HT[(size_t)(1 * HYW + c) * T + t] = gbv * (y.y + dn * zc.y); }
        __syncthreads();
    }
}
__device__ __forceinline__ void p3_mix(Frame& F) {
    LAS float* Tl = (LAS float*)F.lds;
    const float* HT = (const float*)(F.ws + WS_HT); const bf16* O = (const bf16*)(F.ws + WS_O); bf16* MIX = (bf16*)(F.ws + WS_XN);
    for (int u = blockIdx.x; u < M / 32; u += F.G) {
        const int b = u >> 8, t0 = (u & 255) * 32;
        __syncthreads();
        { const float* src = HT + ((size_t)(b * HYW + F.tid) * T + t0);
#pragma unroll
          for (int k = 0; k < 8; ++k) { const f32x4 v = *(const f32x4*)(src + 4 * k); Tl[F.tid * 33 + 4 * k + 0] = v[0]; Tl[F.tid * 33 + 4 * k + 1] = v[1]; Tl[F.tid * 33 + 4 * k + 2] = v[2]; Tl[F.tid * 33 + 4 * k + 3] = v[3]; } }
        __syncthreads();
        for (int jj = 0; jj < 4; ++jj) { const int j = 4 * F.wave + jj; const size_t row = (size_t)b * T + t0 + j;
            float ss = 0.f;
#pragma unroll
            for (int k = 0; k < 8; ++k) { const float x = Tl[(F.lane + 64 * k) * 33 + j]; ss += x * x; }
            float rstd = 1.f / sqrtf(wave_sum(ss) * (1.f / 512.f) + EPS);
            float x[8];
#pragma unroll
            for (int e = 0; e < 8; ++e) x[e] = Tl[(8 * F.lane + e) * 33 + j] * rstd;
            v4u o; o.x = pk2(x[0], x[1]); o.y = pk2(x[2], x[3]); o.z = pk2(x[4], x[5]); o.w = pk2(x[6], x[7]);
            *(v4u*)(MIX + row * D + 512 + 8 * F.lane) = o;
            const v4u a = *(const v4u*)(O + row * 512 + 8 * F.lane);
            float y[8]; y[0] = __builtin_bit_cast(float, a.x << 16); y[1] = __builtin_bit_cast(float, a.x & 0xffff0000u); y[2] = __builtin_bit_cast(float, a.y << 16); y[3] = __builtin_bit_cast(float, a.y & 0xffff0000u);
            y[4] = __builtin_bit_cast(float, a.z << 16); y[5] = __builtin_bit_cast(float, a.z & 0xffff0000u); y[6] = __builtin_bit_cast(float, a.w << 16); y[7] = __builtin_bit_cast(float, a.w & 0xffff0000u);
            ss = 0.f;
#pragma unroll
            for (int e = 0; e < 8; ++e) ss += y[e] * y[e];
            rstd = 1.f / sqrtf(wave_sum(ss) * (1.f / 512.f) + EPS);
            o.x = pk2(y[0] * rstd, y[1] * rstd); o.y = pk2(y[2] * rstd, y[3] * rstd); o.z = pk2(y[4] * rstd, y[5] * rstd); o.w = pk2(y[6] * rstd, y[7] * rstd);
            *(v4u*)(MIX + row * D + 8 * F.lane) = o; }
    }
    __syncthreads();
}

#define XB_TMO      128
#define XB_XCNT(j)  (256  + 64 * (j))
#define XB_XSUB(j)  (1280 + 64 * (j))
#define XB_XGEN(j)  (2304 + 64 * (j))
#define XB_TOP      3328
#define XB_TOPGEN   3392
#define XCD_BAR_WORDS 3456
#define XB_SPIN_CAP (1u << 18)

__device__ __forceinline__ unsigned xb_ld(unsigned* p)              { return __hip_atomic_load(p, __ATOMIC_RELAXED, __HIP_MEMORY_SCOPE_AGENT); }
__device__ __forceinline__ unsigned xb_add(unsigned* p, unsigned v) { return __hip_atomic_fetch_add(p, v, __ATOMIC_RELAXED, __HIP_MEMORY_SCOPE_AGENT); }
__device__ __forceinline__ unsigned xb_xcc_id() { return (unsigned)__builtin_amdgcn_s_getreg((3 << 11) | 20) & 0xFu; }
#define XB_SPIN(cond, bar) do { unsigned _sp = 0; while (cond) { __builtin_amdgcn_s_sleep(1); \
    if ((++_sp & 255u) == 0u) { if (xb_ld(&(bar)[XB_TMO])) break; if (_sp > XB_SPIN_CAP) { atomicAdd(&(bar)[XB_TMO], 1u); break; } } } } while (0)

struct XcdBarrier {
    unsigned* bar; unsigned x;
    volatile LAS unsigned* st;
};

__device__ __forceinline__ XcdBarrier xcd_barrier_post(unsigned* bar, volatile LAS unsigned* st) {
    XcdBarrier b; b.bar = bar; b.x = xb_xcc_id(); b.st = st;
    if (threadIdx.x == 0) (void)xb_add(&bar[XB_XCNT(b.x)], 1u);
    return b;
}
__device__ __forceinline__ void xcd_barrier_complete(unsigned* bar, unsigned x, unsigned& nloc, unsigned& nx) {
    const unsigned G = gridDim.x * gridDim.y * gridDim.z;
    unsigned sum, cnt, mine, sp = 0u;
    for (;;) {
        sum = 0u; cnt = 0u; mine = 0u;
#pragma unroll
        for (unsigned j = 0; j < 16; ++j) { const unsigned c = xb_ld(&bar[XB_XCNT(j)]); sum += c; cnt += (c > 0u) ? 1u : 0u; mine = (j == x) ? c : mine; }
        if (sum == G) break;
        __builtin_amdgcn_s_sleep(1);
        if ((++sp & 255u) == 0u) { if (xb_ld(&bar[XB_TMO])) break; if (sp > XB_SPIN_CAP) { atomicAdd(&bar[XB_TMO], 1u); break; } }
    }
    nloc = mine > 0u ? mine : 1u; nx = cnt > 0u ? cnt : 1u;
}

__device__ __forceinline__ void xcd_barrier(const XcdBarrier& b) {
    asm volatile("s_waitcnt vmcnt(0)" ::: "memory");
    __syncthreads();
    if (threadIdx.x == 0) {
        unsigned* bar = b.bar;
        __builtin_amdgcn_s_waitcnt(0);
        unsigned nloc = b.st[0], nx = b.st[1];
        if (nloc == 0u) { xcd_barrier_complete(bar, b.x, nloc, nx); b.st[0] = nloc; b.st[1] = nx; }
        const unsigned old = xb_add(&bar[XB_XSUB(b.x)], 1u);
        const unsigned gen = old / nloc;
        if (old + 1u == (gen + 1u) * nloc) {
            __builtin_amdgcn_fence(__ATOMIC_RELEASE, "agent");
            asm volatile("s_waitcnt vmcnt(0)" ::: "memory");
            const unsigned og = xb_add(&bar[XB_TOP], 1u);
            const unsigned tg = og / nx;
            if (og + 1u == (tg + 1u) * nx) xb_add(&bar[XB_TOPGEN], 1u);
            else XB_SPIN(xb_ld(&bar[XB_TOPGEN]) == tg, bar);
            __builtin_amdgcn_fence(__ATOMIC_ACQUIRE, "agent");
            xb_add(&bar[XB_XGEN(b.x)], 1u);
            asm volatile("s_waitcnt vmcnt(0)" ::: "memory");
        } else {
            XB_SPIN(xb_ld(&bar[XB_XGEN(b.x)]) == gen, bar);
            __builtin_amdgcn_fence(__ATOMIC_ACQUIRE, "agent");
            asm volatile("s_waitcnt vmcnt(0)" ::: "memory");
        }
    }
    __syncthreads();
}

struct Args { const float* in[24]; float* out; unsigned char* ws; };
__global__ void __launch_bounds__(NWAVES * 64, 2) hymba_fwd(Args args) {
    extern __shared__ __attribute__((aligned(16))) unsigned char lds[];
    cg::grid_group grid = cg::this_grid();
    Frame F;
    F.lds = (LAS unsigned char*)lds;
    F.tid = threadIdx.x; F.lane = F.tid & 63; F.wave = __builtin_amdgcn_readfirstlane(F.tid >> 6);
    F.G = gridDim.x; { const int bx = blockIdx.x; F.vcu = (F.G % 8 == 0) ? (bx % 8) * (F.G / 8) + bx / 8 : bx; }
    F.out = args.out; F.ws = args.ws;
    unsigned char* ws = args.ws;
    bf16* Win_t = (bf16*)(ws + WS_WIN); bf16* Wo_t = (bf16*)(ws + WS_WO); bf16* W1_t = (bf16*)(ws + WS_W1); bf16* W2_t = (bf16*)(ws + WS_W2);
    bf16* XN = (bf16*)(ws + WS_XN); bf16* Qb = (bf16*)(ws + WS_Q); bf16* Kb = (bf16*)(ws + WS_K); bf16* Vb = (bf16*)(ws + WS_V); bf16* Ob = (bf16*)(ws + WS_O); bf16* FFb = (bf16*)(ws + WS_FF);
    const int gw = F.vcu * NWAVES + F.wave, NGW = F.G * NWAVES;

#define PHASE_FENCE() asm volatile("" : "+v"(F.tid), "+v"(F.lane))
    { volatile LAS unsigned* mz = (volatile LAS unsigned*)(F.lds + MISC2_OFF); if (F.tid < 16) mz[F.tid] = 0u; }
    __syncthreads();
    XcdBarrier bar = xcd_barrier_post((unsigned*)ws, (volatile LAS unsigned*)(F.lds + MISC2_OFF));
#define SEAM() do { xcd_barrier(bar); PHASE_FENCE(); } while (0)
#ifndef SKIP_P0
    p0_prologue(F);
#ifdef DUP_P0
    __syncthreads(); p0_prologue(F);
#endif
#endif
    grid.sync(); PHASE_FENCE();
#ifndef SKIP_P1
    {
        pg8::Gemm g{XN, Win_t, M, NPROJ, D}; pg8::StaticOrder S; S.init(M, NPROJ, F.G, (int)blockIdx.x);
        pg8::EpiInProj E{Qb, Kb, Vb, (float*)(ws + WS_UT), kin(3), kin(4), attn_body::C2};
        pg8::gemm_phase<pg8::EpiInProj, pg8::StaticOrder, PG8_ALIGN, PG8_SP2>(F.lds + RING_OFF, g, S, E);
#ifdef DUP_P1
        __syncthreads(); pg8::gemm_phase<pg8::EpiInProj, pg8::StaticOrder, PG8_ALIGN, PG8_SP2>(F.lds + RING_OFF, g, S, E);
#endif
    }
#endif
    SEAM();
    {
        const attn_body::AttnTensors AT{(const attn_body::bf16*)Qb, (const attn_body::bf16*)Kb, (const attn_body::bf16*)Vb, (attn_body::bf16*)Ob};
        const attn_body::StaticOrder S((int)F.G, (int)blockIdx.x);
#ifndef SKIP_ATT
        attn_body::attn_phase<attn_body::StaticOrder>((char*)lds + RING_OFF, AT, S);
#ifdef DUP_ATT
        __syncthreads(); attn_body::attn_phase<attn_body::StaticOrder>((char*)lds + RING_OFF, AT, S);
#endif
#endif
        __syncthreads();
#ifndef SKIP_HY
#ifdef NAIVE_HY
        for (int c = blockIdx.x; c < HYW; c += F.G) hy_unit_naive(F, c);
#else
        for (int c = blockIdx.x; c < HYW; c += F.G) hy_unit_fft(F, c);
#ifdef DUP_HY
        for (int c = blockIdx.x; c < HYW; c += F.G) hy_unit_fft(F, c);
#endif
#endif
#endif
    }
    SEAM();
#ifndef SKIP_P3
    p3_mix(F);
#endif
    SEAM();
    {
        pg8::Gemm g{XN, Wo_t, M, D, D}; pg8::StaticOrder S; S.init(M, D, F.G, (int)blockIdx.x);
        pg8::EpiResF32 E{kin(0), F.out, D};
        pg8::gemm_phase<pg8::EpiResF32, pg8::StaticOrder, PG8_ALIGN, PG8_SP2>(F.lds + RING_OFF, g, S, E);
    }
    SEAM();
    for (int m = gw; m < M; m += NGW) rms_row_to_bf16(F.lane, F.out + (size_t)m * D, XN + (size_t)m * D);
    SEAM();
    {
        pg8::Gemm g{XN, W1_t, M, FF, D}; pg8::StaticOrder S; S.init(M, FF, F.G, (int)blockIdx.x);
        pg8::EpiBf16<2> E{FFb, FF, nullptr, 0, 0, 1.f};
        pg8::gemm_phase<pg8::EpiBf16<2>, pg8::StaticOrder, PG8_ALIGN, PG8_SP2>(F.lds + RING_OFF, g, S, E);
#ifdef DUP_P6
        __syncthreads(); pg8::gemm_phase<pg8::EpiBf16<2>, pg8::StaticOrder, PG8_ALIGN, PG8_SP2>(F.lds + RING_OFF, g, S, E);
#endif
    }
    SEAM();
    {
        pg8::Gemm g{FFb, W2_t, M, D, FF}; pg8::StaticOrder S; S.init(M, D, F.G, (int)blockIdx.x);
        pg8::EpiResF32 E{F.out, F.out, D};
        pg8::gemm_phase<pg8::EpiResF32, pg8::StaticOrder, PG8_ALIGN, PG8_SP2>(F.lds + RING_OFF, g, S, E);
    }
    SEAM();
#ifdef DUP_SYNC
    for (int i_ = 0; i_ < 8; ++i_) grid.sync();
#endif
    {
        const float* fg = kin(23);
        for (int m = gw; m < M; m += NGW) {
            GAS f32x4* xr = (GAS f32x4*)(F.out + (size_t)m * D) + F.lane; const GAS f32x4* gr = (const GAS f32x4*)fg + F.lane;
            f32x4 v[4]; float s = 0.f;
#pragma unroll
            for (int j = 0; j < 4; ++j) { v[j] = xr[64 * j]; s += (v[j].x * v[j].x + v[j].y * v[j].y) + (v[j].z * v[j].z + v[j].w * v[j].w); }
            const float rstd = 1.f / sqrtf(wave_sum(s) * (1.f / D) + EPS);
#pragma unroll
            for (int j = 0; j < 4; ++j) xr[64 * j] = v[j] * rstd * gr[64 * j];
        }
    }
}

extern "C" void kernel_launch(void* const* d_in, const int* in_sizes, int n_in, void* d_out, int out_size, void* d_ws, size_t ws_size, hipStream_t stream) {
    static int grid = 0;
    if (grid == 0) {
        if (n_in != 24 || out_size != M * D || ws_size < WS_END) { fprintf(stderr, "kernel_launch: unexpected shapes (n_in %d out %d ws %zu)\n", n_in, out_size, ws_size); grid = -1; return; }
        int dev = 0, cus = 0, per_cu = 0;
        hipGetDevice(&dev); hipDeviceGetAttribute(&cus, hipDeviceAttributeMultiprocessorCount, dev);
        if (hipFuncSetAttribute((const void*)hymba_fwd, hipFuncAttributeMaxDynamicSharedMemorySize, LDS_BYTES) != hipSuccess) { fprintf(stderr, "kernel_launch: hipFuncSetAttribute failed\n"); grid = -1; return; }
        if (hipOccupancyMaxActiveBlocksPerMultiprocessor(&per_cu, (const void*)hymba_fwd, NWAVES * 64, LDS_BYTES) != hipSuccess || per_cu < 1) { fprintf(stderr, "kernel_launch: occupancy query says %d\n", per_cu); per_cu = 1; }
        (void)hipGetLastError();
        grid = cus < 256 ? cus : 256;
    }
    if (grid < 0) return;
    if (hipMemsetAsync(d_ws, 0, 65536, stream) != hipSuccess) { fprintf(stderr, "kernel_launch: memset failed\n"); return; }
    Args a{};
    for (int i = 0; i < 24; ++i) a.in[i] = (const float*)d_in[i];
    a.out = (float*)d_out; a.ws = (unsigned char*)d_ws;
    void* kargs[] = {&a};
    hipError_t e = hipLaunchCooperativeKernel((const void*)hymba_fwd, dim3(grid), dim3(NWAVES * 64), kargs, LDS_BYTES, stream);
    if (e != hipSuccess) fprintf(stderr, "cooperative launch failed: %s (grid %d)\n", hipGetErrorString(e), grid);
}
```

Before: 1.172 ms.

## Precompute Hyena taps via MFMA GEMM, store U in bf16, fuse post-attention RMSNorm into epilogues

The Hyena long-filter taps are no longer built by a per-channel scalar loop over the hidden features. They now come from one bf16 GEMM of the transposed filter weights against the hidden activations, with the exponential decay applied in a new epilogue, and the result is read back as bf16. The U projection output and filter hidden activations are stored in bf16, and the per-channel Hyena unit is unrolled into vectorised 8-element short convolutions that keep the first-order result in registers. The residual epilogue after the output projection now writes a bf16 copy and accumulates row sums of squares with atomics, and the MLP-in epilogue applies the rsqrt scale, removing a separate RMSNorm pass. The trade-off is lower precision for U, the taps and the hidden activations, plus extra atomics and a larger workspace memset.

```diff
diff --git a/kernel.hip b/kernel.hip
--- a/kernel.hip
+++ b/kernel.hip
@@ -43,7 +43,7 @@
 
 template <int ACT  > struct EpiBf16 {
     static constexpr bool PERM = true, AFTER_DRAIN = false; static_assert(ACT == 0 || ACT == 2, "EpiBf16: ACT is 0 (none) or 2 (squared relu)");
-    bf16_t* O; int ldc; const float* bias; int split_cols; size_t split_stride; float scale0;
+    bf16_t* O; int ldc; const float* bias; int split_cols; size_t split_stride; float scale0; const float* rssq;
     __device__ __forceinline__ void operator()(const f32x4 (&acc)[2][2][4][2], const Unit& u, int wr, int wc, int fr, int fq) const {
         const int row0 = u.pm * BM + wr * 64 + fr; int colt = u.pn * BM; bf16_t* base = O;
         float sc = 1.f; if (split_cols) { const int t = colt / split_cols; base += (size_t)t * split_stride; colt -= t * split_cols; if (t == 0) sc = scale0; }
@@ -56,9 +56,9 @@
 #pragma unroll
         for (int ai = 0; ai < 2; ++ai)
 #pragma unroll
-            for (int m = 0; m < 4; ++m) { bf16_t* rowp = base + (size_t)(row0 + ai * HALF + m * 16) * ldc + col0;
-#pragma unroll
-                for (int bj = 0; bj < 2; ++bj) { f32x4 v0 = acc[ai][bj][m][0] + bv[bj][0], v1 = acc[ai][bj][m][1] + bv[bj][1];
+            for (int m = 0; m < 4; ++m) { bf16_t* rowp = base + (size_t)(row0 + ai * HALF + m * 16) * ldc + col0; const float rs = rssq ? 1.0f / sqrtf(rssq[row0 + ai * HALF + m * 16] * (1.0f / 1024.0f) + 1e-6f) : 1.0f;
+#pragma unroll
+                for (int bj = 0; bj < 2; ++bj) { f32x4 v0 = (acc[ai][bj][m][0] + bv[bj][0]) * rs, v1 = (acc[ai][bj][m][1] + bv[bj][1]) * rs;
                     if (ACT == 2) { v0 = __builtin_elementwise_max(v0, (f32x4){0.f, 0.f, 0.f, 0.f}); v1 = __builtin_elementwise_max(v1, (f32x4){0.f, 0.f, 0.f, 0.f}); v0 = v0 * v0; v1 = v1 * v1; }
                     v0 = v0 * sc; v1 = v1 * sc; u32x4 w; w.x = cvt_pk_bf16(v0[0], v0[1]); w.y = cvt_pk_bf16(v0[2], v0[3]); w.z = cvt_pk_bf16(v1[0], v1[1]); w.w = cvt_pk_bf16(v1[2], v1[3]);
                     *(u32x4*)(rowp + bj * HALF) = w; } }
@@ -67,22 +67,48 @@
 
 struct EpiResF32 {
     static constexpr bool PERM = false, AFTER_DRAIN = false;
-    const float* base; float* out; int ldc;
+    const float* base; float* out; int ldc; bf16_t* ob; float* ssq;
     __device__ __forceinline__ void operator()(const f32x4 (&acc)[2][2][4][2], const Unit& u, int wr, int wc, int fr, int fq) const {
         const int row0 = u.pm * BM + wr * 64 + fr, col0 = u.pn * BM + wc * 32 + 4 * fq;
 #pragma unroll
         for (int ai = 0; ai < 2; ++ai)
 #pragma unroll
-            for (int m = 0; m < 4; ++m) { const size_t off = (size_t)(row0 + ai * HALF + m * 16) * ldc + col0;
+            for (int m = 0; m < 4; ++m) { const size_t off = (size_t)(row0 + ai * HALF + m * 16) * ldc + col0; float ss = 0.f;
 #pragma unroll
                 for (int bj = 0; bj < 2; ++bj)
 #pragma unroll
-                    for (int n = 0; n < 2; ++n) { const size_t o = off + bj * HALF + n * 16; const f32x4 bs = *(const f32x4*)(base + o); *(f32x4*)(out + o) = bs + acc[ai][bj][m][n]; } }
-    }
+                    for (int n = 0; n < 2; ++n) { const size_t o = off + bj * HALF + n * 16; const f32x4 bs = *(const f32x4*)(base + o); const f32x4 r = bs + acc[ai][bj][m][n]; *(f32x4*)(out + o) = r;
+                        if (ob) { typedef unsigned u32x2v __attribute__((ext_vector_type(2))); u32x2v w; w.x = cvt_pk_bf16(r[0], r[1]); w.y = cvt_pk_bf16(r[2], r[3]); *(u32x2v*)(ob + o) = w; }
+                        ss += (r[0] * r[0] + r[1] * r[1]) + (r[2] * r[2] + r[3] * r[3]); }
+                if (ssq) { ss += __shfl_xor(ss, 16); ss += __shfl_xor(ss, 32); if (fq == 0) atomicAdd(ssq + row0 + ai * HALF + m * 16, ss); } }
+    }
+};
+struct EpiTaps {
+    static constexpr bool PERM = true, AFTER_DRAIN = false;
+    bf16_t* O; const float* dl;
+    __device__ __forceinline__ void operator()(const f32x4 (&acc)[2][2][4][2], const Unit& u, int wr, int wc, int fr, int fq) const {
+        const int row0 = u.pm * BM + wr * 64 + fr, col0 = u.pn * BM + wc * 32 + 8 * fq;
+#pragma unroll
+        for (int ai = 0; ai < 2; ++ai)
+#pragma unroll
+            for (int m = 0; m < 4; ++m) { const int row = row0 + ai * HALF + m * 16; const float d = -fabsf(dl[row]) * (1.0f / 8191.0f) * 1.4426950408889634f;
+#pragma unroll
+                for (int bj = 0; bj < 2; ++bj) { const int t0 = col0 + bj * HALF; f32x4 v0 = acc[ai][bj][m][0], v1 = acc[ai][bj][m][1];
+#pragma unroll
+                    for (int e = 0; e < 4; ++e) { v0[e] *= __builtin_amdgcn_exp2f((float)(t0 + e) * d); v1[e] *= __builtin_amdgcn_exp2f((float)(t0 + 4 + e) * d); }
+                    u32x4 w; w.x = cvt_pk_bf16(v0[0], v0[1]); w.y = cvt_pk_bf16(v0[2], v0[3]); w.z = cvt_pk_bf16(v1[0], v1[1]); w.w = cvt_pk_bf16(v1[2], v1[3]);
+                    *(u32x4*)(O + (size_t)row * 8192 + t0) = w; } }
+    }
+};
+struct TapsOrder {
+    int c, G;
+    __device__ bool next(int i, Unit& u) const { int idx; if (G == 256) { if (c < 64) return false; idx = (c - 64) + i * 192; } else idx = c + i * G; if (idx >= 256) return false; u.pm = idx & 7; u.pn = idx >> 3; return true; }
+    __device__ __forceinline__ void a_ready(const Unit&) const {}
+    __device__ __forceinline__ void done(const Unit&) const {}
 };
 struct EpiInProj {
     static constexpr bool PERM = false, AFTER_DRAIN = false;
-    bf16_t* Q; bf16_t* Kb; bf16_t* Vb; float* UT; const float* gq; const float* gk; float qscale;
+    bf16_t* Q; bf16_t* Kb; bf16_t* Vb; bf16_t* UT; const float* gq; const float* gk; float qscale;
     __device__ __forceinline__ void operator()(const f32x4 (&acc)[2][2][4][2], const Unit& u, int wr, int wc, int fr, int fq_) const {
         int fq = fq_; const int row0 = u.pm * BM + wr * 64 + fr;
         if (u.pn >= 3) {
@@ -94,8 +120,8 @@
 #pragma unroll
                     for (int bj = 0; bj < 2; ++bj)
 #pragma unroll
-                        for (int n = 0; n < 2; ++n) { float* p = UT + ((size_t)(b * 1536 + chb + bj * HALF + n * 16) * 8192 + t); const f32x4 v = acc[ai][bj][m][n];
-                            p[0] = v[0]; p[8192] = v[1]; p[2 * 8192] = v[2]; p[3 * 8192] = v[3]; } }
+                        for (int n = 0; n < 2; ++n) { bf16_t* p = UT + ((size_t)(b * 1536 + chb + bj * HALF + n * 16) * 8192 + t); const f32x4 v = acc[ai][bj][m][n]; const unsigned w0 = cvt_pk_bf16(v[0], v[1]), w1 = cvt_pk_bf16(v[2], v[3]);
+                            p[0] = (bf16_t)w0; p[8192] = (bf16_t)(w0 >> 16); p[2 * 8192] = (bf16_t)w1; p[3 * 8192] = (bf16_t)(w1 >> 16); } }
             return;
         }
         asm volatile("" : "+v"(fq));
@@ -521,9 +547,11 @@
 constexpr float EPS = 1e-6f;
 constexpr size_t MiB = 1u << 20;
 constexpr size_t WS_WIN = 2 * MiB, WS_WO = 8 * MiB, WS_W1 = 10 * MiB, WS_W2 = 18 * MiB;
-constexpr size_t WS_HID = 26 * MiB;
+constexpr size_t WS_SSQ = 65536;
+constexpr size_t WS_HIDB = 26 * MiB, WS_W4T = 28 * MiB;
 constexpr size_t WS_Q = 32 * MiB, WS_K = 48 * MiB, WS_V = 52 * MiB, WS_O = 56 * MiB;
 constexpr size_t WS_UT = 72 * MiB;
+constexpr size_t WS_TAPS = 120 * MiB;
 constexpr size_t WS_HT = 168 * MiB;
 constexpr size_t WS_XN = 200 * MiB;
 constexpr size_t WS_FF = 32 * MiB;
@@ -563,7 +591,7 @@
     for (int i = 0; i < NWAVES; ++i) s += red[i];
     return s;
 }
-__device__ __forceinline__ void p0_transpose_item(const float* W, int K, int N, bf16* WT, const float* gA, const float* gB, int split, bool perm, LAS float* scr, int item, int lane) {
+__device__ __forceinline__ void p0_transpose_item(const float* W, int K, int N, bf16* WT, const float* gA, const float* gB, int split, bool perm, LAS float* scr, int item, int lane, int ldo) {
     const int nblk = N / 32, kb = item / nblk, nb = item % nblk, k0 = 64 * kb, n0 = 32 * nb;
 #pragma unroll 8
     for (int i = 0; i < 32; ++i) { const int kk = 2 * i + (lane >> 5), k = k0 + kk; const float g = gA ? (k < split ? gA[k] : gB[k - split]) : 1.0f;
@@ -575,7 +603,7 @@
 #pragma unroll
     for (int j = 0; j < 4; ++j) { const int n = (lane >> 3) + 8 * j; const LAS float* s = scr + (8 * c) * 33 + n;
         v4u o; o.x = pk2(s[0 * 33], s[1 * 33]); o.y = pk2(s[2 * 33], s[3 * 33]); o.z = pk2(s[4 * 33], s[5 * 33]); o.w = pk2(s[6 * 33], s[7 * 33]);
-        *(GAS v4u*)(WT + (size_t)(r0 + n) * K + k0 + 8 * c) = o; }
+        *(GAS v4u*)(WT + (size_t)(r0 + n) * ldo + k0 + 8 * c) = o; }
     LDS_WAIT(); asm volatile("" ::: "memory");
 }
 __device__ __forceinline__ void rms_row_to_bf16(int lane, const float* xrow, bf16* orow) {
@@ -600,15 +628,17 @@
     const int gw = F.vcu * NWAVES + F.wave, NGW = F.G * NWAVES;
     bf16* Win_t = (bf16*)(F.ws + WS_WIN); bf16* Wo_t = (bf16*)(F.ws + WS_WO); bf16* W1_t = (bf16*)(F.ws + WS_W1); bf16* W2_t = (bf16*)(F.ws + WS_W2);
     constexpr int I_IN = (D / 64) * (NPROJ / 32), I_O = (D / 64) * (D / 32), I_1 = (D / 64) * (FF / 32), I_2 = (FF / 64) * (D / 32);
-    constexpr int NITEMS = I_IN + I_O + I_1 + I_2;
+    constexpr int I_4 = NFILT / 32; constexpr int NITEMS = I_IN + I_O + I_1 + I_2 + I_4;
 #pragma unroll 1
     for (int it = gw; it < NITEMS; it += NGW) {
         int r = it;
-        if (r < I_IN) { p0_transpose_item(kin(2), D, NPROJ, Win_t, kin(1), kin(1), D, true, scr, r, F.lane); continue; } r -= I_IN;
-        if (r < I_O) { p0_transpose_item(kin(19), D, D, Wo_t, kin(17), kin(18), 512, false, scr, r, F.lane); continue; } r -= I_O;
-        if (r < I_1) { p0_transpose_item(kin(21), D, FF, W1_t, kin(20), kin(20), D, false, scr, r, F.lane); continue; } r -= I_1;
-        p0_transpose_item(kin(22), FF, D, W2_t, nullptr, nullptr, 0, false, scr, r, F.lane);
-    }
+        if (r < I_IN) { p0_transpose_item(kin(2), D, NPROJ, Win_t, kin(1), kin(1), D, true, scr, r, F.lane, D); continue; } r -= I_IN;
+        if (r < I_O) { p0_transpose_item(kin(19), D, D, Wo_t, kin(17), kin(18), 512, false, scr, r, F.lane, D); continue; } r -= I_O;
+        if (r < I_1) { p0_transpose_item(kin(21), D, FF, W1_t, kin(20), kin(20), D, false, scr, r, F.lane, D); continue; } r -= I_1;
+        if (r < I_2) { p0_transpose_item(kin(22), FF, D, W2_t, nullptr, nullptr, 0, false, scr, r, F.lane, FF); continue; } r -= I_2;
+        p0_transpose_item(kin(13), 64, NFILT, (bf16*)(F.ws + WS_W4T), nullptr, nullptr, 0, false, scr, r, F.lane, 128);
+    }
+    for (int i = gw * 64 + F.lane; i < NFILT * 8; i += NGW * 64) *(GAS v4u*)((bf16*)(F.ws + WS_W4T) + (size_t)(i >> 3) * 128 + 64 + 8 * (i & 7)) = (v4u){0u, 0u, 0u, 0u};
     bf16* XN = (bf16*)(F.ws + WS_XN);
     for (int m = gw; m < M; m += NGW) rms_row_to_bf16(F.lane, kin(0) + (size_t)m * D, XN + (size_t)m * D);
     __syncthreads();
@@ -616,7 +646,7 @@
     LAS float* ha = zs + 32 * 34;
     LAS float* hb = ha + 32 * 64;
     const float* w1 = kin(7); const float* b1 = kin(8); const float* w2 = kin(9); const float* b2 = kin(10); const float* w3 = kin(11); const float* b3 = kin(12); const float* fq = kin(14);
-    float* hid = (float*)(F.ws + WS_HID);
+    bf16* hidb = (bf16*)(F.ws + WS_HIDB);
     const int pl = F.tid >> 6, j = F.tid & 63;
     for (int pb = blockIdx.x; pb < T / 32; pb += F.G) {
 #pragma unroll 1
@@ -644,59 +674,13 @@
 #pragma unroll 4
             for (int k = 0; k < 64; ++k) a += hb[p * 64 + k] * w3[k * 64 + j];
             o[i] = my_sin(fj * a); }
-        *(f32x4*)(hid + (size_t)j * T + pb * 32 + pl * 4) = o;
+#pragma unroll
+        for (int i = 0; i < 4; ++i) { bf16* hr = hidb + (size_t)(pb * 32 + pl * 4 + i) * 128; hr[j] = (bf16)f2bf(o[i]); hr[64 + j] = (bf16)0; }
         __syncthreads();
     }
 }
 __device__ __forceinline__ float sconv(const float* U, int t, float w0, float w1, float w2, float bias) {
     const float um = t > 0 ? U[t - 1] : 0.f, u0 = U[t], up = t < T - 1 ? U[t + 1] : 0.f; return w0 * um + w1 * u0 + w2 * up + bias;
-}
-__device__ __forceinline__ float hy_taps(Frame& F, int n, int c, LAS float* TP, LAS float* red) {
-    const float* hid = (const float*)(F.ws + WS_HID); const float* w4 = kin(13); const float* dl = kin(15);
-    const int cf = (n * 2 + 0) * HYW + c, cb = (n * 2 + 1) * HYW + c;
-    const float df = fabsf(dl[cf]), db = fabsf(dl[cb]);
-    float s = 0.f;
-#pragma unroll 1
-    for (int i = 0; i < 4; ++i) { const int t4 = 4 * (F.tid + 512 * i);
-        f32x4 af = {0.f, 0.f, 0.f, 0.f}, ab = {0.f, 0.f, 0.f, 0.f};
-#pragma unroll 4
-        for (int j = 0; j < 64; ++j) { const f32x4 h4 = *(const f32x4*)(hid + (size_t)j * T + t4); af += h4 * w4[j * NFILT + cf]; ab += h4 * w4[j * NFILT + cb]; }
-#pragma unroll
-        for (int e = 0; e < 4; ++e) { const int t = t4 + e; const float tl = (float)t * (1.0f / (float)(T - 1));
-            const float vf = af[e] * expf(-tl * df), vb = ab[e] * expf(-tl * db);
-            TP[t] = vf; TP[T + t] = vb; s += fabsf(vf) + (t >= 1 ? fabsf(vb) : 0.f); } }
-    const float tot = block_sum(s, red, F.wave, F.lane);
-    return 1.0f / tot;
-}
-__device__ __forceinline__ void hy_unit_naive(Frame& F, int c) {
-    LAS float* TP = (LAS float*)F.lds; LAS f32x2* Z2 = (LAS f32x2*)(F.lds + 65536); LAS float* red = (LAS float*)(F.lds + MISC_OFF + 1024);
-    const float* UT = (const float*)(F.ws + WS_UT); float* HT = (float*)(F.ws + WS_HT);
-    const float* cw = kin(5); const float* cbias = kin(6); const float* skip = kin(16);
-#pragma unroll 1
-    for (int n = 0; n < 2; ++n) {
-        __syncthreads();
-        const float inv = hy_taps(F, n, c, TP, red);
-        const int chz = c, chg = (n + 1) * HYW + c;
-        const float z0 = cw[chz], z1 = cw[UW + chz], z2 = cw[2 * UW + chz], zb = cbias[chz];
-        const float g0 = cw[chg], g1 = cw[UW + chg], g2 = cw[2 * UW + chg], gb = cbias[chg];
-        const float dn = skip[n * HYW + c];
-#pragma unroll 1
-        for (int i = 0; i < 16; ++i) { const int t = F.tid + 512 * i; f32x2 z;
-            if (n == 0) { z.x = sconv(UT + (size_t)(0 * UW + chz) * T, t, z0, z1, z2, zb); z.y = sconv(UT + (size_t)(1 * UW + chz) * T, t, z0, z1, z2, zb); }
-            else { z.x = HT[(size_t)(0 * HYW + c) * T + t]; z.y = HT[(size_t)(1 * HYW + c) * T + t]; }
-            Z2[t] = z; }
-        __syncthreads();
-#pragma unroll 1
-        for (int i = 0; i < 16; ++i) { const int t = F.tid + 512 * i; float a0 = 0.f, a1 = 0.f;
-#pragma unroll 4
-            for (int s = 0; s <= t; ++s) { const float w = TP[t - s]; const f32x2 z = Z2[s]; a0 += w * z.x; a1 += w * z.y; }
-#pragma unroll 4
-            for (int s = t + 1; s < T; ++s) { const float w = TP[T + s - t]; const f32x2 z = Z2[s]; a0 += w * z.x; a1 += w * z.y; }
-            const f32x2 zc = Z2[t];
-            const float ga = sconv(UT + (size_t)(0 * UW + chg) * T, t, g0, g1, g2, gb), gbv = sconv(UT + (size_t)(1 * UW + chg) * T, t, g0, g1, g2, gb);
-            HT[(size_t)(0 * HYW + c) * T + t] = ga * (a0 * inv + dn * zc.x);
-            HT[(size_t)(1 * HYW + c) * T + t] = gbv * (a1 * inv + dn * zc.y); }
-    }
 }
 constexpr int FN = 16384, XPAD_BYTES = (FN + FN / 16) * 8;
 __device__ __forceinline__ int xpad(int a) { return a + ((a >> 6) << 2); }
@@ -773,60 +757,73 @@
     fft_mid<true>(X, H, tid);
     fft_pass16<true>(X, 64, tid); fft_pass16<true>(X, 1024, tid); fft_pass16<true>(X, 16384, tid);
 }
+__device__ __forceinline__ void unpack8(const v4u r, float (&u)[8]) {
+    u[0] = __builtin_bit_cast(float, r.x << 16); u[1] = __builtin_bit_cast(float, r.x & 0xffff0000u); u[2] = __builtin_bit_cast(float, r.y << 16); u[3] = __builtin_bit_cast(float, r.y & 0xffff0000u);
+    u[4] = __builtin_bit_cast(float, r.z << 16); u[5] = __builtin_bit_cast(float, r.z & 0xffff0000u); u[6] = __builtin_bit_cast(float, r.w << 16); u[7] = __builtin_bit_cast(float, r.w & 0xffff0000u);
+}
+__device__ __forceinline__ void sconv8(const bf16* U, int t8, float w0, float w1, float w2, float bias, float (&y)[8]) {
+    float u[8]; unpack8(*(const v4u*)(U + t8), u);
+    const float um = t8 > 0 ? bf2f(U[t8 - 1]) : 0.f, up = t8 + 8 < T ? bf2f(U[t8 + 8]) : 0.f;
+    y[0] = w0 * um + w1 * u[0] + w2 * u[1] + bias; y[7] = w0 * u[6] + w1 * u[7] + w2 * up + bias;
+#pragma unroll
+    for (int e = 1; e < 7; ++e) y[e] = w0 * u[e - 1] + w1 * u[e] + w2 * u[e + 1] + bias;
+}
 __device__ __forceinline__ void hy_unit_fft(Frame& F, int c) {
     LAS f32x2* X = (LAS f32x2*)F.lds; LAS float* red = (LAS float*)(F.lds + XPAD_BYTES);
-    const float* UT = (const float*)(F.ws + WS_UT); float* HT = (float*)(F.ws + WS_HT);
+    const bf16* UT = (const bf16*)(F.ws + WS_UT); float* HT = (float*)(F.ws + WS_HT);
     f32x2* Hs = (f32x2*)((unsigned char*)F.out + (size_t)blockIdx.x * (2 * FN * 8));
     const int tid = F.tid;
     __syncthreads();
     float s0 = 0.f, s1 = 0.f;
     {
-        const float* hid = (const float*)(F.ws + WS_HID); const float* w4 = kin(13); const float* dl = kin(15);
-        const float d00 = fabsf(dl[0 * HYW + c]), d01 = fabsf(dl[1 * HYW + c]), d10 = fabsf(dl[2 * HYW + c]), d11 = fabsf(dl[3 * HYW + c]);
-#pragma unroll 1
-        for (int i = 0; i < 4; ++i) { const int t4 = 4 * (tid + 512 * i);
-            f32x4 a00 = {0.f, 0.f, 0.f, 0.f}, a01 = a00, a10 = a00, a11 = a00;
-#pragma unroll 4
-            for (int j = 0; j < 64; ++j) { const f32x4 h4 = *(const f32x4*)(hid + (size_t)j * T + t4); const float* wr = w4 + j * NFILT + c;
-                a00 += h4 * wr[0]; a01 += h4 * wr[HYW]; a10 += h4 * wr[2 * HYW]; a11 += h4 * wr[3 * HYW]; }
-#pragma unroll
-            for (int e = 0; e < 4; ++e) { const int t = t4 + e; const float tl = (float)t * (1.0f / (float)(T - 1));
-                const float f0 = a00[e] * expf(-tl * d00), b0 = a01[e] * expf(-tl * d01), f1 = a10[e] * expf(-tl * d10), b1 = a11[e] * expf(-tl * d11);
-                X[xpad(t)] = (f32x2){f0, f1}; s0 += fabsf(f0); s1 += fabsf(f1);
-                if (t >= 1) { X[xpad(FN - t)] = (f32x2){b0, b1}; s0 += fabsf(b0); s1 += fabsf(b1); } } }
+        const bf16* TP = (const bf16*)(F.ws + WS_TAPS) + (size_t)c * T;
+#pragma unroll
+        for (int i = 0; i < 2; ++i) { const int t8 = 8 * (tid + 512 * i);
+            float f0[8], b0[8], f1[8], b1[8];
+            unpack8(*(const v4u*)(TP + t8), f0); unpack8(*(const v4u*)(TP + (size_t)HYW * T + t8), b0); unpack8(*(const v4u*)(TP + (size_t)2 * HYW * T + t8), f1); unpack8(*(const v4u*)(TP + (size_t)3 * HYW * T + t8), b1);
+#pragma unroll
+            for (int e = 0; e < 8; ++e) { const int t = t8 + e;
+                X[xpad(t)] = (f32x2){f0[e], f1[e]}; s0 += fabsf(f0[e]); s1 += fabsf(f1[e]);
+                if (t >= 1) { X[xpad(FN - t)] = (f32x2){b0[e], b1[e]}; s0 += fabsf(b0[e]); s1 += fabsf(b1[e]); } } }
         if (tid == 0) X[xpad(T)] = (f32x2){0.f, 0.f};
     }
     s0 = block_sum(s0, red, F.wave, F.lane); s1 = block_sum(s1, red, F.wave, F.lane);
     fft_pass16<false>(X, 16384, tid); fft_pass16<false>(X, 1024, tid); fft_pass16<false>(X, 64, tid); fft_mid<false>(X, nullptr, tid);
     { const float c0 = 0.5f / (s0 * (float)FN), c1 = 0.5f / (s1 * (float)FN);
-#pragma unroll 2
+#pragma unroll 4
       for (int i = 0; i < 32; ++i) { const int p = tid + 512 * i, k = rev4(p), pp = rev4((FN - k) & (FN - 1));
           const f32x2 a = X[xpad(p)], b = X[xpad(pp)];
           Hs[p] = (f32x2){(a.x + b.x) * c0, (a.y - b.y) * c0}; Hs[FN + p] = (f32x2){(a.y + b.y) * c1, (b.x - a.x) * c1}; } }
     __syncthreads();
-    const float* cw = kin(5); const float* cbias = kin(6); const float* skip = kin(16);
-#pragma unroll 1
-    for (int n = 0; n < 2; ++n) {
-        const int chz = c, chg = (n + 1) * HYW + c;
-        const float z0 = cw[chz], z1 = cw[UW + chz], z2 = cw[2 * UW + chz], zb = cbias[chz];
-        const float g0 = cw[chg], g1 = cw[UW + chg], g2 = cw[2 * UW + chg], gb = cbias[chg];
-        const float dn = skip[n * HYW + c];
-#pragma unroll 1
-        for (int i = 0; i < 16; ++i) { const int t = tid + 512 * i; f32x2 z;
-            if (n == 0) { z.x = sconv(UT + (size_t)(0 * UW + chz) * T, t, z0, z1, z2, zb); z.y = sconv(UT + (size_t)(1 * UW + chz) * T, t, z0, z1, z2, zb); }
-            else { z.x = HT[(size_t)(0 * HYW + c) * T + t]; z.y = HT[(size_t)(1 * HYW + c) * T + t]; }
-            X[xpad(t)] = z; X[xpad(T + t)] = (f32x2){0.f, 0.f}; }
-        __syncthreads();
-        fft_conv(X, Hs + n * FN, tid);
-#pragma unroll 1
-        for (int i = 0; i < 16; ++i) { const int t = tid + 512 * i; const f32x2 y = X[xpad(t)]; f32x2 zc;
-            if (n == 0) { zc.x = sconv(UT + (size_t)(0 * UW + chz) * T, t, z0, z1, z2, zb); zc.y = sconv(UT + (size_t)(1 * UW + chz) * T, t, z0, z1, z2, zb); }
-            else { zc.x = HT[(size_t)(0 * HYW + c) * T + t]; zc.y = HT[(size_t)(1 * HYW + c) * T + t]; }
-            const float ga = sconv(UT + (size_t)(0 * UW + chg) * T, t, g0, g1, g2, gb), gbv = sconv(UT + (size_t)(1 * UW + chg) * T, t, g0, g1, g2, gb);
-            HT[(size_t)(0 * HYW + c) * T + t] = ga * (y.x + dn * zc.x);
-            HT[(size_t)(1 * HYW + c) * T + t] = gbv * (y.y + dn * zc.y); }
-        __syncthreads();
-    }
+    const float* cw = kin(5) + c; const float* cbias = kin(6) + c; const float* skip = kin(16) + c;
+    const bf16* U0 = UT + (size_t)c * T; const bf16* U1 = UT + (size_t)(UW + c) * T;
+    float zz[2][2][8];
+    { const float z0 = cw[0], z1 = cw[UW], z2 = cw[2 * UW], zb = cbias[0];
+#pragma unroll
+      for (int i = 0; i < 2; ++i) { const int t8 = 8 * (tid + 512 * i); sconv8(U0, t8, z0, z1, z2, zb, zz[i][0]); sconv8(U1, t8, z0, z1, z2, zb, zz[i][1]);
+#pragma unroll
+          for (int e = 0; e < 8; ++e) { X[xpad(t8 + e)] = (f32x2){zz[i][0][e], zz[i][1][e]}; X[xpad(T + t8 + e)] = (f32x2){0.f, 0.f}; } } }
+    __syncthreads();
+    fft_conv(X, Hs, tid);
+    { const float g0 = cw[HYW], g1 = cw[UW + HYW], g2 = cw[2 * UW + HYW], gb = cbias[HYW], dn = skip[0];
+#pragma unroll
+      for (int i = 0; i < 2; ++i) { const int t8 = 8 * (tid + 512 * i); float ga[8], gbv[8];
+          sconv8(U0 + (size_t)HYW * T, t8, g0, g1, g2, gb, ga); sconv8(U1 + (size_t)HYW * T, t8, g0, g1, g2, gb, gbv);
+#pragma unroll
+          for (int e = 0; e < 8; ++e) { const f32x2 y = X[xpad(t8 + e)]; zz[i][0][e] = ga[e] * (y.x + dn * zz[i][0][e]); zz[i][1][e] = gbv[e] * (y.y + dn * zz[i][1][e]);
+              X[xpad(t8 + e)] = (f32x2){zz[i][0][e], zz[i][1][e]}; X[xpad(T + t8 + e)] = (f32x2){0.f, 0.f}; } } }
+    __syncthreads();
+    fft_conv(X, Hs + FN, tid);
+    { const float g0 = cw[2 * HYW], g1 = cw[UW + 2 * HYW], g2 = cw[2 * UW + 2 * HYW], gb = cbias[2 * HYW], dn = skip[HYW];
+#pragma unroll
+      for (int i = 0; i < 2; ++i) { const int t8 = 8 * (tid + 512 * i); float ga[8], gbv[8];
+          sconv8(U0 + (size_t)2 * HYW * T, t8, g0, g1, g2, gb, ga); sconv8(U1 + (size_t)2 * HYW * T, t8, g0, g1, g2, gb, gbv);
+          f32x4 o0[2], o1[2];
+#pragma unroll
+          for (int e = 0; e < 8; ++e) { const f32x2 y = X[xpad(t8 + e)]; o0[e >> 2][e & 3] = ga[e] * (y.x + dn * zz[i][0][e]); o1[e >> 2][e & 3] = gbv[e] * (y.y + dn * zz[i][1][e]); }
+          *(f32x4*)(HT + (size_t)c * T + t8) = o0[0]; *(f32x4*)(HT + (size_t)c * T + t8 + 4) = o0[1];
+          *(f32x4*)(HT + (size_t)(HYW + c) * T + t8) = o1[0]; *(f32x4*)(HT + (size_t)(HYW + c) * T + t8 + 4) = o1[1]; } }
+    __syncthreads();
 }
 __device__ __forceinline__ void p3_mix(Frame& F) {
     LAS float* Tl = (LAS float*)F.lds;
@@ -958,11 +955,14 @@
 #ifndef SKIP_P1
     {
         pg8::Gemm g{XN, Win_t, M, NPROJ, D}; pg8::StaticOrder S; S.init(M, NPROJ, F.G, (int)blockIdx.x);
-        pg8::EpiInProj E{Qb, Kb, Vb, (float*)(ws + WS_UT), kin(3), kin(4), attn_body::C2};
+        pg8::EpiInProj E{Qb, Kb, Vb, (bf16*)(ws + WS_UT), kin(3), kin(4), attn_body::C2};
         pg8::gemm_phase<pg8::EpiInProj, pg8::StaticOrder, PG8_ALIGN, PG8_SP2>(F.lds + RING_OFF, g, S, E);
-#ifdef DUP_P1
-        __syncthreads(); pg8::gemm_phase<pg8::EpiInProj, pg8::StaticOrder, PG8_ALIGN, PG8_SP2>(F.lds + RING_OFF, g, S, E);
-#endif
+    }
+    {
+        __syncthreads(); PHASE_FENCE();
+        pg8::Gemm g{(const bf16*)(ws + WS_W4T), (const bf16*)(ws + WS_HIDB), NFILT, T, 128}; pg8::TapsOrder S{(int)blockIdx.x, F.G};
+        pg8::EpiTaps E{(bf16*)(ws + WS_TAPS), kin(15)};
+        pg8::gemm_phase<pg8::EpiTaps, pg8::TapsOrder, PG8_ALIGN, PG8_SP2>(F.lds + RING_OFF, g, S, E);
     }
 #endif
     SEAM();
@@ -977,9 +977,7 @@
 #endif
         __syncthreads();
 #ifndef SKIP_HY
-#ifdef NAIVE_HY
-        for (int c = blockIdx.x; c < HYW; c += F.G) hy_unit_naive(F, c);
-#else
+#if 1
         for (int c = blockIdx.x; c < HYW; c += F.G) hy_unit_fft(F, c);
 #ifdef DUP_HY
         for (int c = blockIdx.x; c < HYW; c += F.G) hy_unit_fft(F, c);
@@ -994,15 +992,13 @@
     SEAM();
     {
         pg8::Gemm g{XN, Wo_t, M, D, D}; pg8::StaticOrder S; S.init(M, D, F.G, (int)blockIdx.x);
-        pg8::EpiResF32 E{kin(0), F.out, D};
+        pg8::EpiResF32 E{kin(0), F.out, D, (bf16*)(ws + WS_HT), (float*)(ws + WS_SSQ)};
         pg8::gemm_phase<pg8::EpiResF32, pg8::StaticOrder, PG8_ALIGN, PG8_SP2>(F.lds + RING_OFF, g, S, E);
     }
-    SEAM();
-    for (int m = gw; m < M; m += NGW) rms_row_to_bf16(F.lane, F.out + (size_t)m * D, XN + (size_t)m * D);
     SEAM();
     {
-        pg8::Gemm g{XN, W1_t, M, FF, D}; pg8::StaticOrder S; S.init(M, FF, F.G, (int)blockIdx.x);
-        pg8::EpiBf16<2> E{FFb, FF, nullptr, 0, 0, 1.f};
+        pg8::Gemm g{(const bf16*)(ws + WS_HT), W1_t, M, FF, D}; pg8::StaticOrder S; S.init(M, FF, F.G, (int)blockIdx.x);
+        pg8::EpiBf16<2> E{FFb, FF, nullptr, 0, 0, 1.f, (const float*)(ws + WS_SSQ)};
         pg8::gemm_phase<pg8::EpiBf16<2>, pg8::StaticOrder, PG8_ALIGN, PG8_SP2>(F.lds + RING_OFF, g, S, E);
 #ifdef DUP_P6
         __syncthreads(); pg8::gemm_phase<pg8::EpiBf16<2>, pg8::StaticOrder, PG8_ALIGN, PG8_SP2>(F.lds + RING_OFF, g, S, E);
@@ -1011,7 +1007,7 @@
     SEAM();
     {
         pg8::Gemm g{FFb, W2_t, M, D, FF}; pg8::StaticOrder S; S.init(M, D, F.G, (int)blockIdx.x);
-        pg8::EpiResF32 E{F.out, F.out, D};
+        pg8::EpiResF32 E{F.out, F.out, D, nullptr, nullptr};
         pg8::gemm_phase<pg8::EpiResF32, pg8::StaticOrder, PG8_ALIGN, PG8_SP2>(F.lds + RING_OFF, g, S, E);
     }
     SEAM();
@@ -1044,7 +1040,7 @@
         grid = cus < 256 ? cus : 256;
     }
     if (grid < 0) return;
-    if (hipMemsetAsync(d_ws, 0, 65536, stream) != hipSuccess) { fprintf(stderr, "kernel_launch: memset failed\n"); return; }
+    if (hipMemsetAsync(d_ws, 0, 262144, stream) != hipSuccess) { fprintf(stderr, "kernel_launch: memset failed\n"); return; }
     Args a{};
     for (int i = 0; i < 24; ++i) a.in[i] = (const float*)d_in[i];
     a.out = (float*)d_out; a.ws = (unsigned char*)d_ws;
```

Result: faster. 1.020 ms (-13.0%).
